# Kernel tuning notes

Hardware: AMD Instinct MI355X
Metric: run time of the kernel (lower is better)

The kernel has to match this reference:

```python
import math
import jax
import jax.numpy as jnp
from jax import lax
import numpy as np


D_MODEL = 1024
BATCH = 8
SEQ = 4096
DEPTH = 2

GRID_W = 64
CTX_LEN = 256
EPS = 1e-6
ROPE_BASE = 10000.0

BR_WIDTH = D_MODEL // 2
A_DK = 128
A_DV = 128
A_HEADS = BR_WIDTH // A_DK
A_WIDTH = A_HEADS * A_DV
A_CONV = 5
A_CHUNK = 64
B_HD = 64
B_Q_HEADS = BR_WIDTH // B_HD
B_KV_HEADS = B_Q_HEADS // 4
B_WIDTH = B_Q_HEADS * B_HD
WINDOW = 128
B_BLOCK = 128
C_HD = 128
C_HEADS = BR_WIDTH // C_HD
C_WIDTH = C_HEADS * C_HD
C_CHUNK = 64
N_BRANCH = 3

SPLIT_SIZES = (3 * A_WIDTH, A_WIDTH, 2 * A_HEADS, 2 * A_HEADS,
               B_Q_HEADS * B_HD, 2 * B_KV_HEADS * B_HD, B_WIDTH,
               3 * C_WIDTH, C_WIDTH, N_BRANCH * D_MODEL)
SPLIT_POINTS = tuple(int(v) for v in np.cumsum(SPLIT_SIZES)[:-1])
IN_WIDTH = int(sum(SPLIT_SIZES))


def rms_norm(x, w):
    xf = x.astype(jnp.float32)
    y = xf * lax.rsqrt(jnp.mean(xf * xf, axis=-1, keepdims=True) + EPS)
    return (y * w.astype(jnp.float32)).astype(x.dtype)


def l2_normalize(x):
    xf = x.astype(jnp.float32)
    return xf * lax.rsqrt(jnp.sum(xf * xf, axis=-1, keepdims=True) + EPS)


def to_heads(x, h):
    b, t, _ = x.shape
    return x.reshape(b, t, h, -1).transpose(0, 2, 1, 3)


def from_heads(x):
    b, h, t, d = x.shape
    return x.transpose(0, 2, 1, 3).reshape(b, t, h * d)


def flip_t(a):
    return jnp.flip(a, axis=2)


def rope_angles(pos, n_freq):
    inv = ROPE_BASE ** (-jnp.arange(n_freq, dtype=jnp.float32) / n_freq)
    return pos[:, None] * inv[None, :]


def apply_rot(x, ang):
    x1, x2 = jnp.split(x, 2, axis=-1)
    cos = jnp.cos(ang).astype(x.dtype)
    sin = jnp.sin(ang).astype(x.dtype)
    return jnp.concatenate([x1 * cos - x2 * sin, x1 * sin + x2 * cos], axis=-1)


def apply_axial(x, ang_r, ang_c):
    half = x.shape[-1] // 2
    return jnp.concatenate([apply_rot(x[..., :half], ang_r), apply_rot(x[..., half:], ang_c)], axis=-1)


def short_conv(x, w):
    k = w.shape[0]
    p = k // 2
    return lax.conv_general_dilated(x, w[:, None, :].astype(x.dtype), window_strides=(1,),
                                    padding=[(p, p)], dimension_numbers=('NWC', 'WIO', 'NWC'),
                                    feature_group_count=x.shape[-1])


def gated_delta_chunk(q, k, v, g, beta, s0):
    b, h, t, dk = q.shape
    dv = v.shape[-1]
    c = A_CHUNK
    n = t // c
    q = q.reshape(b, h, n, c, dk)
    k = k.reshape(b, h, n, c, dk)
    v = v.reshape(b, h, n, c, dv)
    g = jnp.cumsum(g.reshape(b, h, n, c), axis=-1)
    beta = beta.reshape(b, h, n, c)
    incl = jnp.tril(jnp.ones((c, c), dtype=bool))
    strict = jnp.tril(jnp.ones((c, c), dtype=bool), -1)
    decay = jnp.exp(jnp.where(incl, g[..., :, None] - g[..., None, :], -jnp.inf))
    kb = k * beta[..., None]
    lmat = jnp.where(strict, jnp.einsum('bhnid,bhnjd->bhnij', kb, k) * decay, 0.0)
    eye = jnp.eye(c, dtype=jnp.float32)
    tinv = lax.linalg.triangular_solve(lmat + eye, jnp.broadcast_to(eye, lmat.shape),
                                       left_side=True, lower=True)
    u = jnp.einsum('bhnij,bhnjd->bhnid', tinv, v * beta[..., None])
    w = jnp.einsum('bhnij,bhnjd->bhnid', tinv, kb * jnp.exp(g)[..., None])
    qk = jnp.einsum('bhnid,bhnjd->bhnij', q, k) * decay
    q_dec = q * jnp.exp(g)[..., None]
    g_last = g[..., -1]
    k_tail = k * jnp.exp(g_last[..., None] - g)[..., None]

    def step(state, inp):
        u_n, w_n, qk_n, qd_n, kt_n, gl_n = inp
        v_new = u_n - jnp.einsum('bhcd,bhde->bhce', w_n, state)
        o_n = jnp.einsum('bhcd,bhde->bhce', qd_n, state) + jnp.einsum('bhij,bhje->bhie', qk_n, v_new)
        state = state * jnp.exp(gl_n)[..., None, None] + jnp.einsum('bhcd,bhce->bhde', kt_n, v_new)
        return state, o_n

    mv = lambda a: jnp.moveaxis(a, 2, 0)
    s_fin, o = lax.scan(step, s0, (mv(u), mv(w), mv(qk), mv(q_dec), mv(k_tail), mv(g_last)))
    return jnp.moveaxis(o, 0, 2).reshape(b, h, t, dv), s_fin


def delta_prep(qkv, b_raw, a_raw, conv_w, a_log, dt_bias):
    qkv = jax.nn.silu(short_conv(qkv, conv_w))
    q, k, v = jnp.split(qkv, 3, axis=-1)
    q = l2_normalize(to_heads(q, A_HEADS)) * (A_DK ** -0.5)
    k = l2_normalize(to_heads(k, A_HEADS))
    v = to_heads(v, A_HEADS).astype(jnp.float32)
    beta = jax.nn.sigmoid(b_raw.astype(jnp.float32)).transpose(0, 2, 1)
    g = -jnp.exp(a_log.astype(jnp.float32))[None, :, None] * jax.nn.softplus(
        (a_raw.astype(jnp.float32) + dt_bias.astype(jnp.float32)).transpose(0, 2, 1))
    return q, k, v, beta, g


def bidir_delta(q, k, v, beta, g, s0_f, s0_b):
    h = A_HEADS
    o_f, s_f = gated_delta_chunk(q, k, v, g[:, :h], beta[:, :h], s0_f)
    o_b, s_b = gated_delta_chunk(flip_t(q), flip_t(k), flip_t(v), flip_t(g[:, h:]), flip_t(beta[:, h:]), s0_b)
    return o_f + flip_t(o_b), s_f, s_b


def gated_head_rmsnorm(o, z, w):
    o = o * lax.rsqrt(jnp.mean(o * o, axis=-1, keepdims=True) + EPS) * w.astype(jnp.float32)
    return (from_heads(o) * jax.nn.silu(z.astype(jnp.float32))).astype(z.dtype)


def window_attention(q, k, v, k_ctx, v_ctx, sink):
    b, t, hq, dh = q.shape
    hkv = k.shape[2]
    grp = hq // hkv
    blk = B_BLOCK
    nb = t // blk
    l = k_ctx.shape[1]
    scale = dh ** -0.5
    qb = q.reshape(b, nb, blk, hkv, grp, dh)
    pad = ((0, 0), (blk, blk), (0, 0), (0, 0))
    kp = jnp.pad(k, pad).reshape(b, nb + 2, blk, hkv, dh)
    vp = jnp.pad(v, pad).reshape(b, nb + 2, blk, hkv, dh)
    kw = jnp.concatenate([kp[:, :-2], kp[:, 1:-1], kp[:, 2:]], axis=2)
    vw = jnp.concatenate([vp[:, :-2], vp[:, 1:-1], vp[:, 2:]], axis=2)
    s_win = jnp.einsum('bnqhgd,bnkhd->bnhgqk', qb, kw).astype(jnp.float32) * scale
    s_ctx = jnp.einsum('bnqhgd,blhd->bnhgql', qb, k_ctx).astype(jnp.float32) * scale
    rel = jnp.arange(3 * blk)[None, :] - blk - jnp.arange(blk)[:, None]
    kpos = jnp.arange(nb)[:, None] * blk - blk + jnp.arange(3 * blk)[None, :]
    valid = (jnp.abs(rel) <= WINDOW)[None] & ((kpos >= 0) & (kpos < t))[:, None, :]
    s_win = jnp.where(valid[None, :, None, None], s_win, -jnp.inf)
    sink_s = jnp.broadcast_to(sink.astype(jnp.float32).reshape(1, 1, hkv, grp, 1, 1), s_win.shape[:-1] + (1,))
    p = jax.nn.softmax(jnp.concatenate([sink_s, s_ctx, s_win], axis=-1), axis=-1)
    p_ctx = p[..., 1:1 + l].astype(v.dtype)
    p_win = p[..., 1 + l:].astype(v.dtype)
    o = (jnp.einsum('bnhgql,blhd->bnqhgd', p_ctx, v_ctx)
         + jnp.einsum('bnhgqk,bnkhd->bnqhgd', p_win, vw))
    return o.reshape(b, t, hq * dh)


def context_attention(q, k, v, sink):
    b, l, hq, dh = q.shape
    hkv = k.shape[2]
    grp = hq // hkv
    qg = q.reshape(b, l, hkv, grp, dh)
    s = jnp.einsum('bqhgd,bkhd->bhgqk', qg, k).astype(jnp.float32) * (dh ** -0.5)
    sink_s = jnp.broadcast_to(sink.astype(jnp.float32).reshape(1, hkv, grp, 1, 1), s.shape[:-1] + (1,))
    p = jax.nn.softmax(jnp.concatenate([sink_s, s], axis=-1), axis=-1)[..., 1:]
    o = jnp.einsum('bhgqk,bkhd->bqhgd', p.astype(v.dtype), v)
    return o.reshape(b, l, hq * dh)


def retention_chunk(q, k, v, log_gamma, s0):
    b, h, t, dk = q.shape
    dv = v.shape[-1]
    c = C_CHUNK
    n = t // c
    q = q.reshape(b, h, n, c, dk)
    k = k.reshape(b, h, n, c, dk)
    v = v.reshape(b, h, n, c, dv)
    idx = jnp.arange(c, dtype=jnp.float32)
    lg = log_gamma.astype(jnp.float32)[:, None]
    incl = jnp.tril(jnp.ones((c, c), dtype=bool))
    dmask = jnp.exp(jnp.where(incl, (idx[:, None] - idx[None, :]) * lg[:, :, None], -jnp.inf))
    o_inner = jnp.einsum('bhnij,bhnje->bhnie',
                         jnp.einsum('bhnid,bhnjd->bhnij', q, k) * dmask[None, :, None], v)
    q_dec = q * jnp.exp((idx + 1.0) * lg)[None, :, None, :, None]
    k_dec = k * jnp.exp((c - 1.0 - idx) * lg)[None, :, None, :, None]
    chunk_dec = jnp.exp(c * lg)[None, :, :, None]

    def step(state, inp):
        qd_n, kd_n, v_n = inp
        o_n = jnp.einsum('bhcd,bhde->bhce', qd_n, state)
        state = state * chunk_dec + jnp.einsum('bhcd,bhce->bhde', kd_n, v_n)
        return state, o_n

    mv = lambda a: jnp.moveaxis(a, 2, 0)
    s_fin, o_cross = lax.scan(step, s0, (mv(q_dec), mv(k_dec), mv(v)))
    o = o_inner + jnp.moveaxis(o_cross, 0, 2)
    return o.reshape(b, h, t, dv), s_fin


def retention_prep(qkv, ang):
    q, k, v = jnp.split(qkv, 3, axis=-1)
    q = to_heads(q, C_HEADS).astype(jnp.float32)
    k = to_heads(k, C_HEADS).astype(jnp.float32) * (C_HD ** -0.5)
    v = to_heads(v, C_HEADS).astype(jnp.float32)
    if ang is not None:
        q = apply_rot(q, ang)
        k = apply_rot(k, ang)
    return q, k, v


def bidir_retention(q, k, v, log_gamma, s0_f, s0_b):
    h = C_HEADS
    o_f, s_f = retention_chunk(q, k, v, log_gamma[:h], s0_f)
    o_b, s_b = retention_chunk(flip_t(q), flip_t(k), flip_t(v), log_gamma[h:], s0_b)
    return o_f + flip_t(o_b), s_f, s_b


def retention_out(o, z, w):
    mu = jnp.mean(o, axis=-1, keepdims=True)
    var = jnp.mean(jnp.square(o - mu), axis=-1, keepdims=True)
    o = from_heads((o - mu) * lax.rsqrt(var + EPS)) * w.astype(jnp.float32)
    return (o * jax.nn.silu(z.astype(jnp.float32))).astype(z.dtype)


def merge_branches(y_a, y_b, y_c, logits, w_br, w_o):
    g_a, g_b, g_c = jnp.split(jax.nn.sigmoid(logits), 3, axis=-1)
    merged = g_a * (y_a @ w_br[0]) + g_b * (y_b @ w_br[1]) + g_c * (y_c @ w_br[2])
    return merged @ w_o


def setup_inputs(seed: int = 0) -> dict:
    key = jax.random.key(seed)
    ks = jax.random.split(key, 18)
    f32 = jnp.float32

    def nrm(k, shape, s):
        return jax.random.normal(k, shape, f32) * s

    x = nrm(ks[0], (BATCH, SEQ, D_MODEL), 1.0)
    c = nrm(ks[1], (BATCH, D_MODEL), 1.0)
    ctx = nrm(ks[2], (BATCH, CTX_LEN, D_MODEL), 1.0)
    c_ctx = nrm(ks[3], (D_MODEL,), 1.0)
    w_ada = nrm(ks[4], (DEPTH, D_MODEL, 3 * D_MODEL), 0.5 * D_MODEL ** -0.5)
    b_ada = nrm(ks[5], (DEPTH, 3 * D_MODEL), 0.02)
    norm_w = 1.0 + nrm(ks[6], (DEPTH, D_MODEL), 0.02)
    w_in = nrm(ks[7], (DEPTH, D_MODEL, IN_WIDTH), D_MODEL ** -0.5)
    a_conv_w = nrm(ks[8], (DEPTH, A_CONV, 3 * A_WIDTH), A_CONV ** -0.5)
    a_log = jnp.log(jax.random.uniform(ks[9], (DEPTH, 2 * A_HEADS), f32, 1.0, 16.0))
    dt = jnp.exp(jax.random.uniform(ks[10], (DEPTH, 2 * A_HEADS), f32, math.log(1e-3), math.log(1e-1)))
    a_dt_bias = dt + jnp.log(-jnp.expm1(-dt))
    a_norm_w = 1.0 + nrm(ks[11], (DEPTH, A_DV), 0.02)
    b_sink = nrm(ks[12], (DEPTH, B_Q_HEADS), 0.5)
    gam = 1.0 - 2.0 ** (-5.0 - np.arange(C_HEADS, dtype=np.float32))
    base = jnp.asarray(np.log(gam) - np.log1p(-gam), f32)
    c_decay = jnp.tile(base, 2)[None, :] + nrm(ks[13], (DEPTH, 2 * C_HEADS), 0.1)
    c_norm_w = 1.0 + nrm(ks[14], (DEPTH, C_WIDTH), 0.02)
    w_branch = nrm(ks[15], (DEPTH, N_BRANCH, BR_WIDTH, D_MODEL), BR_WIDTH ** -0.5)
    w_out = nrm(ks[16], (DEPTH, D_MODEL, D_MODEL), D_MODEL ** -0.5)
    final_norm_w = 1.0 + nrm(ks[17], (D_MODEL,), 0.02)
    return {'x': x, 'c': c, 'ctx': ctx, 'c_ctx': c_ctx, 'w_ada': w_ada, 'b_ada': b_ada,
            'norm_w': norm_w, 'w_in': w_in, 'a_conv_w': a_conv_w, 'a_log': a_log,
            'a_dt_bias': a_dt_bias, 'a_norm_w': a_norm_w, 'b_sink': b_sink, 'c_decay': c_decay,
            'c_norm_w': c_norm_w, 'w_branch': w_branch, 'w_out': w_out, 'final_norm_w': final_norm_w}


def reference(x, c, ctx, c_ctx, w_ada, b_ada, norm_w, w_in, a_conv_w, a_log, a_dt_bias, a_norm_w,
              b_sink, c_decay, c_norm_w, w_branch, w_out, final_norm_w):
    b, t, d = x.shape
    l = ctx.shape[1]
    rows_n = t // GRID_W
    rows = jnp.repeat(jnp.arange(rows_n, dtype=jnp.float32), GRID_W)
    cols = jnp.tile(jnp.arange(GRID_W, dtype=jnp.float32), rows_n)
    n_ax = B_HD // 4
    ang_r = rope_angles(rows, n_ax)[:, None, :]
    ang_c = rope_angles(cols, n_ax)[:, None, :]
    ang_ret = rope_angles(jnp.arange(t, dtype=jnp.float32), C_HD // 2)
    zeros_a = jnp.zeros((b, A_HEADS, A_DK, A_DV), jnp.float32)
    zeros_c = jnp.zeros((b, C_HEADS, C_HD, C_HD), jnp.float32)

    for layer in range(DEPTH):
        mod = jax.nn.silu(c) @ w_ada[layer] + b_ada[layer]
        shift, scale, gate = [m[:, None, :] for m in jnp.split(mod, 3, axis=-1)]
        mod_c = jax.nn.silu(c_ctx) @ w_ada[layer] + b_ada[layer]
        shift_c, scale_c, gate_c = jnp.split(mod_c, 3, axis=-1)
        h = rms_norm(x, norm_w[layer]) * (1.0 + scale) + shift
        hc = rms_norm(ctx, norm_w[layer]) * (1.0 + scale_c) + shift_c
        (a_qkv, a_z, a_beta, a_alpha, b_q, b_kv, b_z, c_qkv, c_z, merge) = jnp.split(
            h @ w_in[layer], SPLIT_POINTS, axis=-1)
        (a_qkv_c, a_z_c, a_beta_c, a_alpha_c, b_q_c, b_kv_c, b_z_c, c_qkv_c, c_z_c, merge_c) = jnp.split(
            hc @ w_in[layer], SPLIT_POINTS, axis=-1)

        qa, ka, va, beta_a, g_a = delta_prep(a_qkv, a_beta, a_alpha, a_conv_w[layer], a_log[layer], a_dt_bias[layer])
        qa_c, ka_c, va_c, beta_ac, g_ac = delta_prep(a_qkv_c, a_beta_c, a_alpha_c, a_conv_w[layer],
                                                     a_log[layer], a_dt_bias[layer])
        o_ac, s_af, s_ab = bidir_delta(qa_c, ka_c, va_c, beta_ac, g_ac, zeros_a, zeros_a)
        o_a, _, _ = bidir_delta(qa, ka, va, beta_a, g_a, s_af, s_ab)
        y_a = gated_head_rmsnorm(o_a, a_z, a_norm_w[layer]).astype(x.dtype)

        q_b = apply_axial(b_q.reshape(b, t, B_Q_HEADS, B_HD), ang_r, ang_c)
        k_b, v_b = jnp.split(b_kv.reshape(b, t, 2 * B_KV_HEADS, B_HD), 2, axis=2)
        k_b = apply_axial(k_b, ang_r, ang_c)
        q_bc = b_q_c.reshape(b, l, B_Q_HEADS, B_HD)
        k_bc, v_bc = jnp.split(b_kv_c.reshape(b, l, 2 * B_KV_HEADS, B_HD), 2, axis=2)
        y_b = (window_attention(q_b, k_b, v_b, k_bc, v_bc, b_sink[layer]) * jax.nn.silu(b_z)).astype(x.dtype)

        log_gamma = jax.nn.log_sigmoid(c_decay[layer].astype(jnp.float32))
        q_c, k_c, v_c = retention_prep(c_qkv, ang_ret)
        q_cc, k_cc, v_cc = retention_prep(c_qkv_c, None)
        o_cc, s_cf, s_cb = bidir_retention(q_cc, k_cc, v_cc, log_gamma, zeros_c, zeros_c)
        o_c, _, _ = bidir_retention(q_c, k_c, v_c, log_gamma, s_cf, s_cb)
        y_c = retention_out(o_c, c_z, c_norm_w[layer]).astype(x.dtype)

        out = merge_branches(y_a, y_b, y_c, merge, w_branch[layer], w_out[layer])
        x_new = x + gate * out

        if layer < DEPTH - 1:
            y_ac = gated_head_rmsnorm(o_ac, a_z_c, a_norm_w[layer]).astype(ctx.dtype)
            y_bc = (context_attention(q_bc, k_bc, v_bc, b_sink[layer]) * jax.nn.silu(b_z_c)).astype(ctx.dtype)
            y_cc = retention_out(o_cc, c_z_c, c_norm_w[layer]).astype(ctx.dtype)
            out_c = merge_branches(y_ac, y_bc, y_cc, merge_c, w_branch[layer], w_out[layer])
            ctx = ctx + gate_c * out_c
        x = x_new

    return rms_norm(x, final_norm_w)
```

## Files before the change

### kernel.hip

```cpp
#ifndef CPU_EMU
#include <hip/hip_runtime.h>
#include <hip/hip_cooperative_groups.h>
#include <cstdio>
#include <cstdint>
namespace cg = cooperative_groups;
#define DEVI __device__ __forceinline__
#define HD __host__ __device__ __forceinline__
#define CFENCE() asm volatile("" ::: "memory")
#define LAUNDER(x) asm volatile("" : "+v"(x))
#define SCHEDB() __builtin_amdgcn_sched_barrier(0)
#else
#define CFENCE() do {} while (0)
#define LAUNDER(x) do {} while (0)
#define SCHEDB() do {} while (0)
#include <cstring>
#include <cmath>
#include <cstdio>
#include <cstdint>
#include <cstddef>
#define DEVI inline
#define HD inline
#endif

#ifndef CPU_EMU
#define LQ __attribute__((address_space(3)))
typedef short bf16x8 __attribute__((ext_vector_type(8)));
typedef float f32x4 __attribute__((ext_vector_type(4)));
typedef short s16x4 __attribute__((ext_vector_type(4)));
typedef long long i64x2 __attribute__((ext_vector_type(2)));
typedef unsigned u32x4 __attribute__((ext_vector_type(4)));
#define MFMA16(a, b, c) __builtin_amdgcn_mfma_f32_16x16x32_bf16(a, b, c, 0, 0, 0)
#define SYNC() __syncthreads()
#define LSYNC() do { asm volatile("s_waitcnt lgkmcnt(0)" ::: "memory"); __builtin_amdgcn_s_barrier(); asm volatile("" ::: "memory"); } while (0)
#define WSYNC() __builtin_amdgcn_wave_barrier()
__device__ __forceinline__ s16x4 trread(LQ const unsigned char* p) { return __builtin_bit_cast(s16x4, __builtin_amdgcn_ds_read_tr16_b64_v4i16((LQ s16x4*)p)); }
__device__ __forceinline__ float shfl_f(float v, int src) { return __shfl(v, src, 64); }
#define RFL(x) __builtin_amdgcn_readfirstlane(x)
#define FEXP(x) __expf(x)
#else
#define LQ
using simt::bf16x8; using simt::f32x4; using simt::s16x4;
typedef long long i64x2 __attribute__((vector_size(16)));
typedef unsigned u32x4 __attribute__((vector_size(16)));
#define MFMA16(a, b, c) simt::mfma16(a, b, c)
#define SYNC() simt::syncthreads()
#define LSYNC() simt::syncthreads()
#define WSYNC() ((void)simt::shfl(0.f, 0))
inline s16x4 trread(const unsigned char* p) { return simt::tr16_b64(p); }
inline float shfl_f(float v, int src) { return simt::shfl(v, src); }
#define RFL(x) (x)
#define FEXP(x) expf(x)
#endif

#ifndef NB
#define NB 8
#endif
#ifndef SEQ
#define SEQ 4096
#endif
#ifndef CTXL
#define CTXL 256
#endif
constexpr int DM = 1024, INW = 8464, GRIDW = 64;
constexpr int ML = NB * SEQ, MC = NB * CTXL, MT = ML + MC;
constexpr int N1 = 3840;
constexpr int NZ = 1536;
constexpr int NMG = 3072;
constexpr float EPSF = 1e-6f;
constexpr int NLAYER = 2;
static_assert(MT % 256 == 0 && ML % 256 == 0, "row tiles");
constexpr int NCH_C = CTXL / 64, NCH_L = SEQ / 64, NSTEP = NCH_C + NCH_L;

typedef unsigned short bf16_t;
struct alignas(16) U4 { unsigned x, y, z, w; };
DEVI void st16l(LQ unsigned char* p, const U4& w) { u32x4 t; t[0] = w.x; t[1] = w.y; t[2] = w.z; t[3] = w.w; *(LQ u32x4*)p = t; }
DEVI U4 ld16l(LQ const unsigned char* p) { const u32x4 t = *(LQ const u32x4*)p; U4 w; w.x = t[0]; w.y = t[1]; w.z = t[2]; w.w = t[3]; return w; }

constexpr size_t MiB = 1u << 20;
constexpr size_t al1(size_t x) { return (x + MiB - 1) & ~(MiB - 1); }
constexpr size_t WS_CTL = 0;
constexpr size_t WS_MOD = 256 * 1024;
constexpr size_t WS_WAB = 512 * 1024;
constexpr size_t WS_TAX = 640 * 1024;
constexpr size_t WS_W1 = 1 * MiB;
constexpr size_t WS_WZ = WS_W1 + al1((size_t)2 * N1 * DM * 2);
constexpr size_t WS_WM = WS_WZ + al1((size_t)2 * NZ * DM * 2);
constexpr size_t WS_WB = WS_WM + al1((size_t)2 * NMG * DM * 2);
constexpr size_t WS_WO = WS_WB + al1((size_t)2 * 3 * DM * 512 * 2);
constexpr size_t WS_G = WS_WO + al1((size_t)2 * DM * DM * 2);
constexpr size_t WS_BETA = WS_G + al1((size_t)MT * 8 * 4);
constexpr size_t WS_CTX1 = WS_BETA + al1((size_t)MT * 8 * 4);
constexpr size_t WS_XN = WS_CTX1 + al1((size_t)MC * DM * 4);
constexpr size_t WS_AQKV = WS_XN + al1((size_t)MT * DM * 2);
constexpr size_t WS_CQKV = WS_AQKV + al1((size_t)MT * 1536 * 2);
constexpr size_t WS_BQ = WS_CQKV + al1((size_t)MT * 1536 * 2);
constexpr size_t WS_BKV = WS_BQ + al1((size_t)MT * 512 * 2);
constexpr size_t WS_PA = WS_BKV + al1((size_t)MT * 256 * 2);
constexpr size_t WS_PC = WS_PA + al1((size_t)MT * 512 * 2);
constexpr size_t WS_T = WS_PC + al1((size_t)MT * 512 * 2);
constexpr size_t WS_HALO = WS_T + al1((size_t)(MT / 64) * 8 * 8192);
constexpr size_t WS_GC = WS_HALO + al1((size_t)(MT / 64) * 4 * 1536 * 2);
constexpr size_t WS_TRET = WS_GC + al1((size_t)MT * 8 * 4);
constexpr size_t WS_END = WS_TRET + al1((size_t)2 * SEQ * 64 * 4);
static_assert(WS_CQKV + (size_t)MT * NMG * 2 <= WS_END, "L overlay");
static_assert(WS_END <= (size_t)512 * MiB, "workspace");

struct Params {
    const float *x, *c, *ctx, *c_ctx, *w_ada, *b_ada, *norm_w, *w_in, *a_conv_w, *a_log, *a_dt_bias, *a_norm_w, *b_sink, *c_decay, *c_norm_w, *w_branch, *w_out, *final_norm_w;
    float* out; unsigned char* ws;
    int ph_lo, ph_hi;
};

#ifdef CPU_EMU
inline float u2f(unsigned u) { float f; memcpy(&f, &u, 4); return f; }
inline unsigned f2u(float f) { unsigned u; memcpy(&u, &f, 4); return u; }
#else
DEVI float u2f(unsigned u) { return __uint_as_float(u); }
DEVI unsigned f2u(float f) { return __float_as_uint(f); }
#endif
DEVI float bf2f(bf16_t h) { return u2f((unsigned)h << 16); }
DEVI bf16_t f2bf(float f) { unsigned u = f2u(f); return (bf16_t)((u + 0x7fffu + ((u >> 16) & 1u)) >> 16); }
#ifndef CPU_EMU
typedef float f32x2_t __attribute__((ext_vector_type(2))); typedef __bf16 bf16x2_t __attribute__((ext_vector_type(2)));
__device__ __forceinline__ unsigned pk2(float lo, float hi) { const f32x2_t v = {lo, hi}; const bf16x2_t b = __builtin_convertvector(v, bf16x2_t); return __builtin_bit_cast(unsigned, b); }
#else
DEVI unsigned pk2(float lo, float hi) { return (unsigned)f2bf(lo) | ((unsigned)f2bf(hi) << 16); }
#endif
DEVI float lo16(unsigned w) { return u2f(w << 16); }
DEVI float hi16(unsigned w) { return u2f(w & 0xffff0000u); }
DEVI float sigmoidf_(float x) { return 1.0f / (1.0f + expf(-x)); }
DEVI float siluf_(float x) { return x / (1.0f + expf(-x)); }
DEVI float softplusf_(float x) { return x > 20.f ? x : log1pf(expf(x)); }
DEVI void unpack8(const U4& w, float* v) { v[0] = lo16(w.x); v[1] = hi16(w.x); v[2] = lo16(w.y); v[3] = hi16(w.y); v[4] = lo16(w.z); v[5] = hi16(w.z); v[6] = lo16(w.w); v[7] = hi16(w.w); }
DEVI U4 pack8(const float* v) { U4 w; w.x = pk2(v[0], v[1]); w.y = pk2(v[2], v[3]); w.z = pk2(v[4], v[5]); w.w = pk2(v[6], v[7]); return w; }

struct Ctx { int tid, bid, nblk; };
struct TI { long id, n; };
DEVI TI thread_info(const Ctx& c) {
    const int wave = c.tid >> 6, lane = c.tid & 63;
    return TI{((long)wave * c.nblk + c.bid) * 64 + lane, (long)c.nblk * 512};
}

struct Views {
    float *MOD, *WAB, *TAX, *TRET, *GC; bf16_t *W1, *WZ, *WM, *WB, *WO; float *G, *BETA, *CTX1; bf16_t *XN, *AQKV, *CQKV, *BQ, *BKV, *PA, *PC, *Y, *Z, *L, *MRG, *T, *HALO;
};
DEVI Views make_views(unsigned char* ws) {
    Views v;
    v.MOD = (float*)(ws + WS_MOD); v.WAB = (float*)(ws + WS_WAB); v.TAX = (float*)(ws + WS_TAX); v.TRET = (float*)(ws + WS_TRET); v.GC = (float*)(ws + WS_GC); v.W1 = (bf16_t*)(ws + WS_W1); v.WZ = (bf16_t*)(ws + WS_WZ); v.WM = (bf16_t*)(ws + WS_WM); v.WB = (bf16_t*)(ws + WS_WB); v.WO = (bf16_t*)(ws + WS_WO);
    v.G = (float*)(ws + WS_G); v.BETA = (float*)(ws + WS_BETA); v.CTX1 = (float*)(ws + WS_CTX1);
    v.XN = (bf16_t*)(ws + WS_XN); v.AQKV = (bf16_t*)(ws + WS_AQKV); v.CQKV = (bf16_t*)(ws + WS_CQKV); v.BQ = (bf16_t*)(ws + WS_BQ); v.BKV = (bf16_t*)(ws + WS_BKV);
    v.PA = (bf16_t*)(ws + WS_PA); v.PC = (bf16_t*)(ws + WS_PC); v.Y = v.AQKV; v.Z = v.CQKV; v.L = v.CQKV; v.MRG = v.XN; v.T = (bf16_t*)(ws + WS_T); v.HALO = (bf16_t*)(ws + WS_HALO);
    return v;
}

HD int map_g1(int n) { return n < 1536 ? n : (n < 2048 ? 2064 + (n - 1536) : (n < 2304 ? 2576 + (n - 2048) : 3344 + (n - 2304))); }
HD int map_z(int n) { return n < 512 ? 1536 + n : (n < 1024 ? 2832 + (n - 512) : 4880 + (n - 1024)); }

DEVI float wave_sum(float v, int lane) {
#pragma unroll
    for (int o = 32; o >= 1; o >>= 1) v += shfl_f(v, lane ^ o);
    return v;
}
template <int W> DEVI float grp_sum(float v, int lane) {
#pragma unroll
    for (int o = W / 2; o >= 1; o >>= 1) v += shfl_f(v, lane ^ o);
    return v;
}
DEVI f32x4 ldg4(const float* p) { f32x4 v; __builtin_memcpy(&v, p, 16); return v; }
DEVI void stg4(float* p, const f32x4& v) { __builtin_memcpy(p, &v, 16); }

DEVI void prep_tile(const Ctx& cx, LQ unsigned char* lds, const float* src, int ld, int srccol0, int k0, bf16_t* dst, int K, int n0) {
    LQ float* tl = (LQ float*)lds; const int tid = cx.tid;
    { const int r = tid >> 4, c4 = (tid & 15) * 4;
#pragma unroll
      for (int rr = 0; rr < 64; rr += 32) { const f32x4 w = ldg4(src + (size_t)(k0 + r + rr) * ld + srccol0 + c4);
#pragma unroll
          for (int e = 0; e < 4; ++e) tl[(r + rr) * 65 + c4 + e] = w[e]; } }
    SYNC();
    { const int n = tid >> 3, kc = (tid & 7) * 8; float a[8];
#pragma unroll
      for (int e = 0; e < 8; ++e) a[e] = tl[(kc + e) * 65 + n];
      *(U4*)(dst + (size_t)(n0 + n) * K + k0 + kc) = pack8(a); }
    SYNC();
}
DEVI void phase_prep(const Ctx& cx, const Params& p, LQ unsigned char* lds) {
    const Views v = make_views(p.ws); const TI ti = thread_info(cx);
    constexpr int T1 = (N1 / 64) * 16, TZ = (NZ / 64) * 16, TM = (NMG / 64) * 16, TB = 3 * 16 * 8, TO = 16 * 16, TL = T1 + TZ + TM + TB + TO;
    for (int t = cx.bid; t < NLAYER * TL; t += cx.nblk) {
        const int l = t / TL; int r = t % TL;
        const float* win = p.w_in + (size_t)l * DM * INW;
        if (r < T1) { const int nt = r / 16, kt = r % 16; prep_tile(cx, lds, win, INW, map_g1(nt * 64), kt * 64, v.W1 + (size_t)l * N1 * DM, DM, nt * 64); continue; } r -= T1;
        if (r < TZ) { const int nt = r / 16, kt = r % 16; prep_tile(cx, lds, win, INW, map_z(nt * 64), kt * 64, v.WZ + (size_t)l * NZ * DM, DM, nt * 64); continue; } r -= TZ;
        if (r < TM) { const int nt = r / 16, kt = r % 16; prep_tile(cx, lds, win, INW, 5392 + nt * 64, kt * 64, v.WM + (size_t)l * NMG * DM, DM, nt * 64); continue; } r -= TM;
        if (r < TB) { const int br = r / 128, r2 = r % 128, nt = r2 / 8, kt = r2 % 8; prep_tile(cx, lds, p.w_branch + ((size_t)l * 3 + br) * 512 * DM, DM, nt * 64, kt * 64, v.WB + ((size_t)l * 3 + br) * DM * 512, 512, nt * 64); continue; } r -= TB;
        { const int nt = r / 16, kt = r % 16; prep_tile(cx, lds, p.w_out + (size_t)l * DM * DM, DM, nt * 64, kt * 64, v.WO + (size_t)l * DM * DM, DM, nt * 64); }
    }
    long tb = ti.id; LAUNDER(tb);
    for (long i = tb; i < (long)NLAYER * 16 * DM; i += ti.n) { const int l = (int)(i / (16 * DM)), j = (int)((i / DM) % 16), k = (int)(i % DM); v.WAB[i] = p.w_in[((size_t)l * DM + k) * INW + 2048 + j]; }
    LAUNDER(tb);
    for (long i = tb; i < 64 * 16; i += ti.n) { const int pos = (int)(i >> 4), f = (int)(i & 15); const float ang = (float)pos * powf(10000.0f, -(float)f / 16.0f); v.TAX[i] = cosf(ang); v.TAX[1024 + i] = sinf(ang); }
    LAUNDER(tb);
    for (long i = tb; i < (long)SEQ * 64; i += ti.n) { const int pos = (int)(i >> 6), f = (int)(i & 63); const float ang = (float)pos * powf(10000.0f, -(float)f / 64.0f); v.TRET[i] = cosf(ang); v.TRET[(size_t)SEQ * 64 + i] = sinf(ang); }
    const long nmod = (long)NLAYER * (NB + 1) * 3072;
    LAUNDER(tb);
    for (long i = tb; i < nmod; i += ti.n) {
        const int l = (int)(i / ((NB + 1) * 3072)), rem = (int)(i % ((NB + 1) * 3072)), b = rem / 3072, n = rem % 3072;
        const float* cv = b < NB ? p.c + (size_t)b * DM : p.c_ctx;
        const float* w = p.w_ada + (size_t)l * DM * 3072 + n;
        float acc = 0.f;
#pragma unroll 8
        for (int k = 0; k < DM; ++k) { const float cvk = cv[k]; acc += (cvk / (1.0f + FEXP(-cvk))) * w[(size_t)k * 3072]; }
        v.MOD[i] = acc + p.b_ada[l * 3072 + n];
    }
}

DEVI const float* xrow_in(const Params& p, const Views& v, int layer, int m) {
    if (layer == 0) return m < ML ? p.x + (size_t)m * DM : p.ctx + (size_t)(m - ML) * DM;
    return m < ML ? p.out + (size_t)m * DM : v.CTX1 + (size_t)(m - ML) * DM;
}
DEVI void phase_norm(const Ctx& cx, const Params& p, int layer) {
    const Views v = make_views(p.ws);
    const int wave = RFL(cx.tid >> 6), lane = cx.tid & 63;
    const float* nw = p.norm_w + layer * DM; const float* wab = v.WAB + (size_t)layer * 16 * DM;
    for (int qd = wave * cx.nblk + cx.bid; qd < MT / 4; qd += 8 * cx.nblk) {
        f32x4 xv[4][4];
#pragma unroll
        for (int r = 0; r < 4; ++r) { const int m = 4 * qd + r; const float* xr = xrow_in(p, v, layer, m); float ss = 0.f;
#pragma unroll
            for (int j = 0; j < 4; ++j) { xv[r][j] = ldg4(xr + 256 * j + 4 * lane); ss += xv[r][j][0] * xv[r][j][0] + xv[r][j][1] * xv[r][j][1] + xv[r][j][2] * xv[r][j][2] + xv[r][j][3] * xv[r][j][3]; }
            ss = wave_sum(ss, lane);
            const float rr = 1.0f / sqrtf(ss * (1.0f / DM) + EPSF);
            const int b = m < ML ? m / SEQ : NB; const float* mod = v.MOD + ((size_t)layer * (NB + 1) + b) * 3072;
#pragma unroll
            for (int j = 0; j < 4; ++j) { const int k0 = 256 * j + 4 * lane; const f32x4 n4 = ldg4(nw + k0), s4 = ldg4(mod + 1024 + k0), h4 = ldg4(mod + k0);
#pragma unroll
                for (int e = 0; e < 4; ++e) xv[r][j][e] = xv[r][j][e] * rr * n4[e] * (1.0f + s4[e]) + h4[e];
                unsigned long long w = (unsigned long long)pk2(xv[r][j][0], xv[r][j][1]) | ((unsigned long long)pk2(xv[r][j][2], xv[r][j][3]) << 32);
                *(unsigned long long*)(v.XN + (size_t)m * DM + k0) = w; } }
        float mine[4] = {0.f, 0.f, 0.f, 0.f};
#pragma unroll 2
        for (int jj = 0; jj < 16; ++jj) { float a[4] = {0.f, 0.f, 0.f, 0.f};
#pragma unroll
            for (int j = 0; j < 4; ++j) { const f32x4 w4 = ldg4(wab + jj * DM + 256 * j + 4 * lane);
#pragma unroll
                for (int r = 0; r < 4; ++r) a[r] += xv[r][j][0] * w4[0] + xv[r][j][1] * w4[1] + xv[r][j][2] * w4[2] + xv[r][j][3] * w4[3]; }
#pragma unroll
            for (int r = 0; r < 4; ++r) { a[r] = wave_sum(a[r], lane); if (lane == jj) mine[r] = a[r]; } }
#pragma unroll
        for (int r = 0; r < 4; ++r) { const size_t m = (size_t)4 * qd + r;
            if (lane < 8) v.BETA[m * 8 + lane] = sigmoidf_(mine[r]);
            else if (lane < 16) v.G[m * 8 + lane - 8] = -expf(p.a_log[layer * 8 + lane - 8]) * softplusf_(mine[r] + p.a_dt_bias[layer * 8 + lane - 8]); }
    }
}

template <int PRB = 0> DEVI void phase_conv(const Ctx& cx, const Params& p, int layer) {
    const Views v = make_views(p.ws); const TI ti = thread_info(cx);
    const float* cw = p.a_conv_w + (size_t)layer * 5 * 1536;
    for (long it = ti.id; it < (long)(MT / 64) * 1536; it += ti.n) {
        const int gch = (int)(it / 1536), c = (int)(it % 1536);
        const bool lat = gch < ML / 64; const int ci = lat ? gch % NCH_L : (gch - ML / 64) % NCH_C; const bool first = ci == 0, last = ci == (lat ? NCH_L : NCH_C) - 1;
        bf16_t* col = v.AQKV + (size_t)gch * 64 * 1536 + c;
        const float w0 = cw[c], w1 = cw[1536 + c], w2 = cw[2 * 1536 + c], w3 = cw[3 * 1536 + c], w4 = cw[4 * 1536 + c];
        float xv[68];
        xv[0] = first ? 0.f : bf2f(v.HALO[((size_t)(gch - 1) * 4 + 2) * 1536 + c]); xv[1] = first ? 0.f : bf2f(v.HALO[((size_t)(gch - 1) * 4 + 3) * 1536 + c]);
        xv[66] = last ? 0.f : bf2f(v.HALO[((size_t)(gch + 1) * 4 + 0) * 1536 + c]); xv[67] = last ? 0.f : bf2f(v.HALO[((size_t)(gch + 1) * 4 + 1) * 1536 + c]);
#pragma unroll
        for (int t = 0; t < 64; ++t) xv[2 + t] = bf2f(col[(size_t)t * 1536]);
#pragma unroll
        for (int t = 0; t < 64; ++t) { const float y = w0 * xv[t] + w1 * xv[t + 1] + w2 * xv[t + 2] + w3 * xv[t + 3] + w4 * xv[t + 4];
            if (PRB) v.PA[((size_t)gch * 64 + t) * 512 + (c & 511)] = f2bf(y / (1.0f + FEXP(-y))); else col[(size_t)t * 1536] = f2bf(y / (1.0f + FEXP(-y))); }
    }
}

DEVI void phase_prep2(const Ctx& cx, const Params& p, int layer) {
    const Views v = make_views(p.ws);
    const int wave = RFL(cx.tid >> 6), lane = cx.tid & 63;
    for (int m = wave * cx.nblk + cx.bid; m < MT; m += 8 * cx.nblk) {
        {
            bf16_t* ptr = v.AQKV + (size_t)m * 1536 + 16 * lane; float f[16]; unpack8(*(const U4*)ptr, f); unpack8(*(const U4*)(ptr + 8), f + 8);
            float ss = 0.f;
#pragma unroll
            for (int e = 0; e < 16; ++e) ss += f[e] * f[e];
            ss = grp_sum<8>(ss, lane);
            const float sc = (1.0f / sqrtf(ss + EPSF)) * (lane < 32 ? 0.08838834764831845f : 1.0f);
#pragma unroll
            for (int e = 0; e < 16; ++e) f[e] *= sc;
            *(U4*)ptr = pack8(f); *(U4*)(ptr + 8) = pack8(f + 8);
        }
        if (m < ML && lane < 40) {
            const int t = m % SEQ, hh = lane >> 2, pu = lane & 3, half = pu >> 1, ch = pu & 1; const int pos = half == 0 ? t / GRIDW : t % GRIDW;
            bf16_t* ptr = (hh < 8 ? v.BQ + (size_t)m * 512 + hh * 64 : v.BKV + (size_t)m * 256 + (hh - 8) * 64) + half * 32 + ch * 8;
            float x1[8], x2[8]; unpack8(*(const U4*)ptr, x1); unpack8(*(const U4*)(ptr + 16), x2);
            const float* cs = v.TAX + pos * 16 + ch * 8; const float* sn = cs + 1024;
#pragma unroll
            for (int e = 0; e < 8; ++e) { const float a = x1[e], bb = x2[e]; x1[e] = a * cs[e] - bb * sn[e]; x2[e] = a * sn[e] + bb * cs[e]; }
            *(U4*)ptr = pack8(x1); *(U4*)(ptr + 16) = pack8(x2);
        }
        {
            const int which = lane >> 5, h = (lane >> 3) & 3, pu = lane & 7;
            bf16_t* ptr = v.CQKV + (size_t)m * 1536 + which * 512 + h * 128 + pu * 8;
            const float sc = which == 1 ? 0.08838834764831845f : 1.0f;
            if (m < ML) {
                float x1[8], x2[8]; unpack8(*(const U4*)ptr, x1); unpack8(*(const U4*)(ptr + 64), x2);
                const float* cs = v.TRET + (size_t)(m % SEQ) * 64 + pu * 8; const float* sn = cs + (size_t)SEQ * 64;
#pragma unroll
                for (int e = 0; e < 8; ++e) { const float a = x1[e] * sc, bb = x2[e] * sc; x1[e] = a * cs[e] - bb * sn[e]; x2[e] = a * sn[e] + bb * cs[e]; }
                *(U4*)ptr = pack8(x1); *(U4*)(ptr + 64) = pack8(x2);
            } else if (which == 1) {
                float x1[8], x2[8]; unpack8(*(const U4*)ptr, x1); unpack8(*(const U4*)(ptr + 64), x2);
#pragma unroll
                for (int e = 0; e < 8; ++e) { x1[e] *= sc; x2[e] *= sc; }
                *(U4*)ptr = pack8(x1); *(U4*)(ptr + 64) = pack8(x2);
            }
        }
    }
}

DEVI void phase_y(const Ctx& cx, const Params& p, int layer) {
    const Views v = make_views(p.ws);
    const int wave = RFL(cx.tid >> 6), lane = cx.tid & 63;
    const int mrows = layer == 0 ? MT : ML;
    for (int m = wave * cx.nblk + cx.bid; m < mrows; m += 8 * cx.nblk) {
        const int c0 = 8 * lane; float o[8], z[8], y[8];
        {   unpack8(*(const U4*)(v.PA + (size_t)m * 512 + c0), o); unpack8(*(const U4*)(v.Z + (size_t)m * 1536 + c0), z);
            float ss = 0.f;
#pragma unroll
            for (int e = 0; e < 8; ++e) ss += o[e] * o[e];
            ss = grp_sum<16>(ss, lane); const float rs = 1.0f / sqrtf(ss * (1.0f / 128.0f) + EPSF);
            const float* w = p.a_norm_w + layer * 128 + (c0 & 127);
#pragma unroll
            for (int e = 0; e < 8; ++e) y[e] = o[e] * rs * w[e] * (z[e] / (1.0f + FEXP(-z[e])));
            *(U4*)(v.Y + (size_t)m * 512 + c0) = pack8(y); }
        {   unpack8(*(const U4*)(v.BQ + (size_t)m * 512 + c0), o); unpack8(*(const U4*)(v.Z + (size_t)m * 1536 + 512 + c0), z);
#pragma unroll
            for (int e = 0; e < 8; ++e) y[e] = o[e] * (z[e] / (1.0f + FEXP(-z[e])));
            *(U4*)(v.Y + ((size_t)MT + m) * 512 + c0) = pack8(y); }
        {   unpack8(*(const U4*)(v.PC + (size_t)m * 512 + c0), o); unpack8(*(const U4*)(v.Z + (size_t)m * 1536 + 1024 + c0), z);
            float sm = 0.f;
#pragma unroll
            for (int e = 0; e < 8; ++e) sm += o[e];
            const float mu = grp_sum<16>(sm, lane) * (1.0f / 128.0f); float qv = 0.f;
#pragma unroll
            for (int e = 0; e < 8; ++e) { o[e] -= mu; qv += o[e] * o[e]; }
            const float rs = 1.0f / sqrtf(grp_sum<16>(qv, lane) * (1.0f / 128.0f) + EPSF);
            const float* w = p.c_norm_w + layer * 512 + c0;
#pragma unroll
            for (int e = 0; e < 8; ++e) y[e] = o[e] * rs * w[e] * (z[e] / (1.0f + FEXP(-z[e])));
            *(U4*)(v.Y + ((size_t)2 * MT + m) * 512 + c0) = pack8(y); }
    }
}

DEVI void phase_final(const Ctx& cx, const Params& p) {
    const int wave = RFL(cx.tid >> 6), lane = cx.tid & 63;
    for (int m = wave * cx.nblk + cx.bid; m < ML; m += 8 * cx.nblk) {
        float* xr = p.out + (size_t)m * DM; f32x4 xv[4]; float ss = 0.f;
#pragma unroll
        for (int j = 0; j < 4; ++j) { xv[j] = ldg4(xr + 256 * j + 4 * lane); ss += xv[j][0] * xv[j][0] + xv[j][1] * xv[j][1] + xv[j][2] * xv[j][2] + xv[j][3] * xv[j][3]; }
        ss = wave_sum(ss, lane);
        const float r = 1.0f / sqrtf(ss * (1.0f / DM) + EPSF);
#pragma unroll
        for (int j = 0; j < 4; ++j) { const f32x4 w4 = ldg4(p.final_norm_w + 256 * j + 4 * lane); f32x4 o4;
#pragma unroll
            for (int e = 0; e < 4; ++e) o4[e] = xv[j][e] * r * w4[e];
            stg4(xr + 256 * j + 4 * lane, o4); }
    }
}

DEVI bf16x8 ld8g(const bf16_t* p) { bf16x8 v; __builtin_memcpy(&v, p, 16); return v; }
DEVI bf16x8 ld8l(LQ const unsigned char* p) { return *(LQ const bf16x8*)p; }
DEVI bf16x8 ld44l(LQ const unsigned char* p) { i64x2 t; t[0] = *(LQ const long long*)p; t[1] = *(LQ const long long*)(p + 32); return __builtin_bit_cast(bf16x8, t); }
DEVI f32x4 ld4fl(LQ const unsigned char* p) { return *(LQ const f32x4*)p; }
DEVI bf16x8 packb(const f32x4& x0, const f32x4& x1) { u32x4 t; t[0] = pk2(x0[0], x0[1]); t[1] = pk2(x0[2], x0[3]); t[2] = pk2(x1[0], x1[1]); t[3] = pk2(x1[2], x1[3]); return __builtin_bit_cast(bf16x8, t); }
DEVI float wave_incl_scan(float v, int lane) {
#pragma unroll
    for (int d = 1; d < 64; d <<= 1) { const float t = shfl_f(v, lane - d < 0 ? 0 : lane - d); if (lane >= d) v += t; }
    return v;
}
DEVI int chain_row0(int b, int dir, int n) {
    if (n < NCH_C) { const int c = dir ? NCH_C - 1 - n : n; return ML + b * CTXL + 64 * c; }
    int c = n - NCH_C; if (dir) c = NCH_L - 1 - c; return b * SEQ + 64 * c;
}

constexpr int TM_WAVE_BYTES = 16384 + 512;
DEVI void phase_tmat(const Ctx& cx, const Params& p, LQ unsigned char* lds, int layer) {
    const Views v = make_views(p.ws);
    const int wave = RFL(cx.tid >> 6), lane = cx.tid & 63, q = lane >> 4, c = lane & 15;
    LQ unsigned char* wl = lds + wave * TM_WAVE_BYTES;
    LQ float* Am = (LQ float*)wl; LQ float* tab = (LQ float*)(wl + 16384);
    const int nitem = (MT / 64) * 8;
    for (int item = wave * cx.nblk + cx.bid; item < nitem; item += 8 * cx.nblk) {
        const int gchunk = item >> 3, h = (item >> 1) & 3, dir = item & 1; const size_t m0 = (size_t)gchunk * 64;
        { const size_t m = m0 + (dir ? 63 - lane : lane); const float g = v.G[m * 8 + dir * 4 + h], be = v.BETA[m * 8 + dir * 4 + h];
          const float gc = wave_incl_scan(g, lane); tab[lane] = gc; tab[64 + lane] = be; v.GC[m * 8 + dir * 4 + h] = gc; }
        bf16x8 fr[4][4];
#pragma unroll
        for (int t = 0; t < 4; ++t) { const int row = 16 * t + c; const size_t m = m0 + (dir ? 63 - row : row);
#pragma unroll
            for (int s2 = 0; s2 < 4; ++s2) fr[t][s2] = ld8g(v.AQKV + m * 1536 + 512 + h * 128 + 32 * s2 + 8 * q); }
        WSYNC();
#pragma unroll
        for (int it = 0; it < 4; ++it)
#pragma unroll
            for (int jt = 0; jt <= it; ++jt) {
                f32x4 acc = {0.f, 0.f, 0.f, 0.f};
#pragma unroll
                for (int s2 = 0; s2 < 4; ++s2) acc = MFMA16(fr[it][s2], fr[jt][s2], acc);
                const int col = 16 * jt + c; const float gcol = tab[col];
#pragma unroll
                for (int r = 0; r < 4; ++r) { const int row = 16 * it + 4 * q + r;
                    Am[row * 64 + col] = row > col ? tab[64 + row] * acc[r] * FEXP(tab[row] - gcol) : 0.f; }
            }
        WSYNC();
        float x[64];
#pragma unroll
        for (int i = 0; i < 64; ++i) {
            float sacc = (i == lane) ? 1.f : 0.f;
#pragma unroll
            for (int j4 = 0; j4 < (i + 3) / 4; ++j4) { const f32x4 a4 = ld4fl((LQ const unsigned char*)(Am + i * 64 + j4 * 4));
#pragma unroll
                for (int e = 0; e < 4; ++e) if (4 * j4 + e < i) sacc -= a4[e] * x[4 * j4 + e]; }
            x[i] = sacc;
        }
        WSYNC();
        LQ bf16_t* Ti = (LQ bf16_t*)wl;
#pragma unroll
        for (int i = 0; i < 64; ++i) Ti[i * 64 + lane] = f2bf(x[i]);
        WSYNC();
        bf16_t* Tg = v.T + (size_t)item * 4096;
#pragma unroll
        for (int j = 0; j < 8; ++j) { const int piece = lane + 64 * j; *(U4*)(Tg + piece * 8) = ld16l(wl + piece * 16); }
        WSYNC();
    }
}

constexpr int SC_KB = 0, SC_QB = 17408, SC_TB = 34816, SC_PB = 44032, SC_VB = 53248, SC_SC = 62464, SC_BUF = 63744;
template <int MIX, int DIR, int PF = 0> DEVI void scan_chain(const Ctx& cx, const Params& p, const Views& v, LQ unsigned char* lds, int layer, int b, int h, int half) {
    const int tid = cx.tid, wave = RFL(tid >> 6), lane = tid & 63, q = lane >> 4, c = lane & 15;
    const bool helper = wave >= 4; const int ht = tid - 256;
    const bf16_t* QKV = MIX == 0 ? v.AQKV : v.CQKV; bf16_t* PARK = MIX == 0 ? v.PA : v.PC;
    const float lgam = MIX == 1 ? -softplusf_(-p.c_decay[layer * 8 + DIR * 4 + h]) : 0.f;
    U4 kreg[4], qreg[4], treg[2], vreg[2]; float breg = 1.f, greg = 0.f, bsc = 1.f;
    auto hload = [&](int n) {
        const size_t m0 = (size_t)chain_row0(b, DIR, n);
        const bf16_t* base = QKV + m0 * 1536 + h * 128;
#pragma unroll
        for (int j = 0; j < 4; ++j) { const int piece = ht + 256 * j, row = piece >> 4, c16 = piece & 15; const int off = (DIR ? 63 - row : row) * 1536 + c16 * 8;
            kreg[j] = *(const U4*)(base + 512 + off); qreg[j] = *(const U4*)(base + off); }
        if (MIX == 0) { const bf16_t* Tg = v.T + ((size_t)(m0 / 64) * 8 + h * 2 + DIR) * 4096;
#pragma unroll
            for (int j = 0; j < 2; ++j) treg[j] = *(const U4*)(Tg + (ht + 256 * j) * 8); }
#pragma unroll
        for (int j = 0; j < 2; ++j) { const int piece = ht + 256 * j, row = piece >> 3, c8 = piece & 7; vreg[j] = *(const U4*)(base + 1024 + 64 * half + (DIR ? 63 - row : row) * 1536 + c8 * 8); }
        if (MIX == 0 && wave == 4) { const size_t m = m0 + (DIR ? 63 - ht : ht); greg = v.GC[m * 8 + DIR * 4 + h]; breg = v.BETA[m * 8 + DIR * 4 + h]; bsc = v.GC[(m0 + (DIR ? 0 : 63)) * 8 + DIR * 4 + h]; }
    };
    auto hwrite = [&](int bufi) {
        LQ unsigned char* B = lds + bufi * SC_BUF;
#pragma unroll
        for (int j = 0; j < 4; ++j) { const int piece = ht + 256 * j, row = piece >> 4, c16 = piece & 15;
            st16l(B + SC_KB + row * 272 + c16 * 16, kreg[j]); st16l(B + SC_QB + row * 272 + c16 * 16, qreg[j]); }
#pragma unroll
        for (int j = 0; j < 2; ++j) { const int piece = ht + 256 * j, row = piece >> 3, c8 = piece & 7;
            if (MIX == 0) st16l(B + SC_TB + row * 144 + c8 * 16, treg[j]);
            st16l(B + SC_VB + row * 144 + c8 * 16, vreg[j]); }
        if (wave == 4) { LQ float* sc = (LQ float*)(B + SC_SC);
            float Gc, g63;
            if (MIX == 0) { Gc = greg; g63 = bsc; } else { Gc = (float)(ht + 1) * lgam; g63 = 64.f * lgam; }
            const float Gam = FEXP(Gc);
            sc[ht] = -breg * Gam; sc[64 + ht] = Gam; sc[128 + ht] = FEXP(g63 - Gc); sc[192 + ht] = Gc; sc[256 + ht] = breg; }
    };
    auto ptile = [&](LQ unsigned char* B, int it, int jt, bool zr) {
        LQ const float* sc = (LQ const float*)(B + SC_SC);
        f32x4 acc = {0.f, 0.f, 0.f, 0.f};
#pragma unroll
        for (int s2 = 0; s2 < 4; ++s2) acc = MFMA16(ld8l(B + SC_QB + (16 * it + c) * 272 + (32 * s2 + 8 * q) * 2), ld8l(B + SC_KB + (16 * jt + c) * 272 + (32 * s2 + 8 * q) * 2), acc);
        const int col = 16 * jt + c; const float gcol = sc[192 + col];
        const f32x4 grow = ld4fl(B + SC_SC + (192 + 16 * it + 4 * q) * 4);
#pragma unroll
        for (int r = 0; r < 4; ++r) { const int row = 16 * it + 4 * q + r;
            *(LQ bf16_t*)(B + SC_PB + row * 144 + col * 2) = f2bf(row >= col ? acc[r] * FEXP(grow[r] - gcol) : 0.f);
            if (zr) *(LQ bf16_t*)(B + SC_PB + row * 144 + (col + 16) * 2) = 0; }
    };
    auto hscore = [&](int bufi) {
        LQ unsigned char* B = lds + bufi * SC_BUF;
        if (wave == 4) { ptile(B, 0, 0, true); ptile(B, 1, 1, false); }
        else if (wave == 5) { ptile(B, 1, 0, false); ptile(B, 2, 2, true); ptile(B, 3, 3, false); }
        else if (wave == 6) { ptile(B, 2, 0, false); ptile(B, 2, 1, false); ptile(B, 3, 2, false); }
        else { ptile(B, 3, 0, false); ptile(B, 3, 1, false); }
    };
    if (helper) {
        hload(0); hwrite(0); if (NSTEP > 1) hload(1);
        LSYNC();
        for (int n = 0; n < NSTEP; ++n) {
            if (!(PF & 4)) hscore(n & 1);
            LSYNC();
            if (n + 1 < NSTEP && !(PF & 16)) hwrite((n + 1) & 1);
            if (n + 2 < NSTEP && !(PF & 1)) hload(n + 2);
            LSYNC();
        }
    } else {
        f32x4 St[8];
#pragma unroll
        for (int t = 0; t < 8; ++t) St[t] = (f32x4){0.f, 0.f, 0.f, 0.f};
        const int arow = 8 * (c >> 2) + (c & 3);
        LSYNC();
        for (int n = 0; n < NSTEP; ++n) {
            LQ unsigned char* B = lds + (n & 1) * SC_BUF; LQ const float* sc = (LQ const float*)(B + SC_SC);
            f32x4 o[4], vn[4];
            if (PF & 8) { LSYNC(); LSYNC(); continue; }
            {
                bf16x8 Sb[4];
#pragma unroll
                for (int s2 = 0; s2 < 4; ++s2) Sb[s2] = packb(St[2 * s2], St[2 * s2 + 1]);
                f32x4 R[4];
                bf16x8 fq[2][4], fk[2][4];
#pragma unroll
                for (int s2 = 0; s2 < 4; ++s2) { const int off = arow * 272 + (32 * s2 + 8 * q) * 2; fq[0][s2] = ld8l(B + SC_QB + off); if (MIX == 0) fk[0][s2] = ld8l(B + SC_KB + off); }
#pragma unroll
                for (int i = 0; i < 4; ++i) {
                    if (i < 3) {
#pragma unroll
                        for (int s2 = 0; s2 < 4; ++s2) { const int off = (32 * ((i + 1) >> 1) + 4 * ((i + 1) & 1) + arow) * 272 + (32 * s2 + 8 * q) * 2; fq[(i + 1) & 1][s2] = ld8l(B + SC_QB + off); if (MIX == 0) fk[(i + 1) & 1][s2] = ld8l(B + SC_KB + off); } }
                    const int r0 = 32 * (i >> 1) + 8 * q + 4 * (i & 1);
                    const f32x4 Gm = ld4fl(B + SC_SC + (64 + r0) * 4);
                    const s16x4 vraw = trread(B + SC_VB + (r0 + (c >> 2)) * 144 + (16 * wave + 4 * (c & 3)) * 2);
                    f32x4 Vt; Vt[0] = bf2f((bf16_t)vraw[0]); Vt[1] = bf2f((bf16_t)vraw[1]); Vt[2] = bf2f((bf16_t)vraw[2]); Vt[3] = bf2f((bf16_t)vraw[3]);
                    f32x4 a4 = {0.f, 0.f, 0.f, 0.f}; if (MIX == 0) { a4 = ld4fl(B + SC_SC + r0 * 4); Vt = Vt * ld4fl(B + SC_SC + (256 + r0) * 4); }
                    f32x4 aK = {0.f, 0.f, 0.f, 0.f}, aQ = {0.f, 0.f, 0.f, 0.f};
                    SCHEDB();
#pragma unroll
                    for (int s2 = 0; s2 < 4; ++s2) { aQ = MFMA16(fq[i & 1][s2], Sb[s2], aQ); if (MIX == 0) aK = MFMA16(fk[i & 1][s2], Sb[s2], aK); }
                    SCHEDB();
                    o[i] = Gm * aQ;
                    if (MIX == 0) R[i] = Vt + a4 * aK; else vn[i] = Vt;
                }
                if (MIX == 0) {
                    bf16x8 Rb[2]; Rb[0] = packb(R[0], R[1]); Rb[1] = packb(R[2], R[3]);
                    bf16x8 tf[6];
                    tf[0] = ld8l(B + SC_TB + arow * 144 + (8 * q) * 2); tf[1] = ld8l(B + SC_TB + (4 + arow) * 144 + (8 * q) * 2);
                    tf[2] = ld8l(B + SC_TB + (32 + arow) * 144 + (8 * q) * 2); tf[3] = ld8l(B + SC_TB + (32 + arow) * 144 + (32 + 8 * q) * 2);
                    tf[4] = ld8l(B + SC_TB + (36 + arow) * 144 + (8 * q) * 2); tf[5] = ld8l(B + SC_TB + (36 + arow) * 144 + (32 + 8 * q) * 2);
                    const f32x4 z4 = {0.f, 0.f, 0.f, 0.f};
                    SCHEDB();
                    vn[0] = MFMA16(tf[0], Rb[0], z4); vn[1] = MFMA16(tf[1], Rb[0], z4);
                    vn[2] = MFMA16(tf[3], Rb[1], MFMA16(tf[2], Rb[0], z4)); vn[3] = MFMA16(tf[5], Rb[1], MFMA16(tf[4], Rb[0], z4));
                }
            }
            LSYNC();
            {
                bf16x8 vnb[2], veb[2];
                vnb[0] = packb(vn[0], vn[1]); vnb[1] = packb(vn[2], vn[3]);
                { f32x4 ve[4];
#pragma unroll
                  for (int i = 0; i < 4; ++i) ve[i] = ld4fl(B + SC_SC + (128 + 32 * (i >> 1) + 8 * q + 4 * (i & 1)) * 4) * vn[i];
                  veb[0] = packb(ve[0], ve[1]); veb[1] = packb(ve[2], ve[3]); }
                { bf16x8 pf[6];
                  pf[0] = ld8l(B + SC_PB + arow * 144 + (8 * q) * 2); pf[1] = ld8l(B + SC_PB + (4 + arow) * 144 + (8 * q) * 2);
                  pf[2] = ld8l(B + SC_PB + (32 + arow) * 144 + (8 * q) * 2); pf[3] = ld8l(B + SC_PB + (32 + arow) * 144 + (32 + 8 * q) * 2);
                  pf[4] = ld8l(B + SC_PB + (36 + arow) * 144 + (8 * q) * 2); pf[5] = ld8l(B + SC_PB + (36 + arow) * 144 + (32 + 8 * q) * 2);
                  SCHEDB();
                  o[0] = MFMA16(pf[0], vnb[0], o[0]); o[1] = MFMA16(pf[1], vnb[0], o[1]);
                  o[2] = MFMA16(pf[3], vnb[1], MFMA16(pf[2], vnb[0], o[2])); o[3] = MFMA16(pf[5], vnb[1], MFMA16(pf[4], vnb[0], o[3])); }
                const float g63 = sc[64 + 63];
#pragma unroll
                for (int tp = 0; tp < 8; tp += 4) {
                    s16x4 lo[4][2], hi[4][2];
#pragma unroll
                    for (int t = 0; t < 4; ++t)
#pragma unroll
                        for (int s2 = 0; s2 < 2; ++s2) { const int colb = (32 * ((tp + t) >> 1) + 8 * (c & 3) + 4 * ((tp + t) & 1)) * 2;
                            lo[t][s2] = trread(B + SC_KB + (32 * s2 + 8 * q + (c >> 2)) * 272 + colb);
                            hi[t][s2] = trread(B + SC_KB + (32 * s2 + 8 * q + 4 + (c >> 2)) * 272 + colb); }
                    SCHEDB();
#pragma unroll
                    for (int t = 0; t < 4; ++t) { f32x4 acc = St[tp + t] * g63;
#pragma unroll
                        for (int s2 = 0; s2 < 2; ++s2) { bf16x8 kt; kt[0] = lo[t][s2][0]; kt[1] = lo[t][s2][1]; kt[2] = lo[t][s2][2]; kt[3] = lo[t][s2][3]; kt[4] = hi[t][s2][0]; kt[5] = hi[t][s2][1]; kt[6] = hi[t][s2][2]; kt[7] = hi[t][s2][3];
                            acc = MFMA16(kt, veb[s2], acc); }
                        St[tp + t] = acc; }
                }
                const size_t m0 = (size_t)chain_row0(b, DIR, n);
#pragma unroll
                for (int i = 0; i < 4; ++i)
#pragma unroll
                    for (int r = 0; r < 4; ++r) { const int row = 32 * (i >> 1) + 8 * q + 4 * (i & 1) + r; const size_t m = m0 + (DIR ? 63 - row : row);
                        bf16_t* pp = PARK + m * 512 + h * 128 + 64 * half + 16 * wave + c;
                        if (!(PF & 2)) *pp = f2bf(DIR == 0 ? o[i][r] : bf2f(*pp) + o[i][r]); else if (o[i][r] == 12345.678f) *pp = 0; }
            }
            LSYNC();
        }
    }
}
template <int DIR, int PF = 0> DEVI void phase_scan(const Ctx& cx, const Params& p, LQ unsigned char* lds, int layer) {
    const Views v = make_views(p.ws);
    const int nitem = NB * 4 * 2;
    for (int item = cx.bid; item < nitem; item += cx.nblk) scan_chain<0, DIR, PF>(cx, p, v, lds, layer, item >> 3, (item >> 1) & 3, item & 1);
    CFENCE();
    for (int item = (cx.bid + cx.nblk - (nitem % cx.nblk)) % cx.nblk; item < nitem; item += cx.nblk) scan_chain<1, DIR, PF>(cx, p, v, lds, layer, item >> 3, (item >> 1) & 3, item & 1);
}

constexpr int AT_V = 9216, AT_BUF = 18432;
template <bool CTXQ, int PRB = 0> DEVI void attn_unit(const Ctx& cx, const Params& p, const Views& v, LQ unsigned char* lds, int layer, int b, int hkv, int blk) {
    const int tid = cx.tid, wave = RFL(tid >> 6), lane = tid & 63, q = lane >> 4, c = lane & 15;
    const int g = wave >> 1, rh = wave & 1, hq = 4 * hkv + g;
    const size_t mq0 = (CTXQ ? (size_t)ML + (size_t)b * CTXL : (size_t)b * SEQ) + 64 * blk + 32 * rh;
    bf16x8 qf[2][2];
#pragma unroll
    for (int i = 0; i < 2; ++i)
#pragma unroll
        for (int s2 = 0; s2 < 2; ++s2) qf[i][s2] = ld8g(v.BQ + (mq0 + 16 * i + c) * 512 + hq * 64 + 32 * s2 + 8 * q);
    const int wlo = CTXQ ? 0 : (2 - blk > 0 ? 2 - blk : 0), whi = CTXQ ? 0 : (NCH_L + 2 - blk < 5 ? NCH_L + 2 - blk : 5);
    const int ntile = NCH_C + (whi - wlo);
    const int lrow = tid >> 3, lpc = tid & 7;
    auto tile_row0 = [&](int j, int& tstart) -> size_t { if (j < NCH_C) { tstart = -100000; return (size_t)ML + (size_t)b * CTXL + 64 * j; } tstart = 64 * (blk - 2 + wlo + (j - NCH_C)); return (size_t)b * SEQ + tstart; };
    U4 kreg, vreg;
    auto tload = [&](int j) { int ts; const size_t r0 = tile_row0(j, ts); const bf16_t* src = v.BKV + (r0 + lrow) * 256 + hkv * 64 + lpc * 8; kreg = *(const U4*)src; vreg = *(const U4*)(src + 128); };
    auto twrite = [&](int bufi) { LQ unsigned char* B = lds + bufi * AT_BUF; st16l(B + lrow * 144 + lpc * 16, kreg); st16l(B + AT_V + lrow * 144 + lpc * 16, vreg); };
    float mrun[2], lrun[2]; f32x4 ot[4][2];
    mrun[0] = mrun[1] = p.b_sink[layer * 8 + hq]; lrun[0] = lrun[1] = 1.0f;
#pragma unroll
    for (int dt = 0; dt < 4; ++dt) { ot[dt][0] = (f32x4){0.f, 0.f, 0.f, 0.f}; ot[dt][1] = (f32x4){0.f, 0.f, 0.f, 0.f}; }
    SYNC();
    tload(0); twrite(0);
    SYNC();
    for (int j = 0; j < ntile; ++j) {
        LQ unsigned char* B = lds + (j & 1) * AT_BUF;
        if (j + 1 < ntile) tload(j + 1);
        int tstart; (void)tile_row0(j, tstart);
        f32x4 st[4][2];
#pragma unroll
        for (int kt = 0; kt < 4; ++kt) {
            const bf16x8 k0 = ld8l(B + (16 * kt + c) * 144 + (8 * q) * 2), k1 = ld8l(B + (16 * kt + c) * 144 + (32 + 8 * q) * 2);
#pragma unroll
            for (int i = 0; i < 2; ++i) { f32x4 acc = {0.f, 0.f, 0.f, 0.f}; acc = MFMA16(k0, qf[i][0], acc); acc = MFMA16(k1, qf[i][1], acc); st[kt][i] = acc * 0.125f; }
        }
        if (j >= NCH_C) {
#pragma unroll
            for (int i = 0; i < 2; ++i) { const int tq = 64 * blk + 32 * rh + 16 * i + c;
#pragma unroll
                for (int kt = 0; kt < 4; ++kt)
#pragma unroll
                    for (int r = 0; r < 4; ++r) { const int d = tstart + 16 * kt + 4 * q + r - tq; if (d > 128 || d < -128) st[kt][i][r] = -INFINITY; } }
        }
        bf16x8 pb[2][2];
#pragma unroll
        for (int i = 0; i < 2; ++i) {
            float mx = st[0][i][0];
#pragma unroll
            for (int kt = 0; kt < 4; ++kt)
#pragma unroll
                for (int r = 0; r < 4; ++r) mx = fmaxf(mx, st[kt][i][r]);
            mx = fmaxf(mx, shfl_f(mx, lane ^ 16)); mx = fmaxf(mx, shfl_f(mx, lane ^ 32));
            const float mnew = fmaxf(mrun[i], mx), alpha = FEXP(mrun[i] - mnew);
            float ls = 0.f;
#pragma unroll
            for (int kt = 0; kt < 4; ++kt)
#pragma unroll
                for (int r = 0; r < 4; ++r) { const float e = FEXP(st[kt][i][r] - mnew); st[kt][i][r] = e; ls += e; }
            ls += shfl_f(ls, lane ^ 16); ls += shfl_f(ls, lane ^ 32);
            lrun[i] = lrun[i] * alpha + ls; mrun[i] = mnew;
#pragma unroll
            for (int dt = 0; dt < 4; ++dt) ot[dt][i] = ot[dt][i] * alpha;
            pb[i][0] = packb(st[0][i], st[1][i]); pb[i][1] = packb(st[2][i], st[3][i]);
        }
#pragma unroll
        for (int dt = 0; dt < 4; ++dt)
#pragma unroll
            for (int ks = 0; ks < 2; ++ks) {
                const s16x4 lo = trread(B + AT_V + (32 * ks + 4 * q + (c >> 2)) * 144 + (16 * dt + 4 * (c & 3)) * 2);
                const s16x4 hi = trread(B + AT_V + (32 * ks + 16 + 4 * q + (c >> 2)) * 144 + (16 * dt + 4 * (c & 3)) * 2);
                bf16x8 vt; vt[0] = lo[0]; vt[1] = lo[1]; vt[2] = lo[2]; vt[3] = lo[3]; vt[4] = hi[0]; vt[5] = hi[1]; vt[6] = hi[2]; vt[7] = hi[3];
                ot[dt][0] = MFMA16(vt, pb[0][ks], ot[dt][0]); ot[dt][1] = MFMA16(vt, pb[1][ks], ot[dt][1]);
            }
        if (j + 1 < ntile) twrite((j + 1) & 1);
        SYNC();
    }
#pragma unroll
    for (int i = 0; i < 2; ++i) { const float il = 1.0f / lrun[i];
#pragma unroll
        for (int dt = 0; dt < 4; ++dt) { const f32x4 o4 = ot[dt][i] * il;
            unsigned long long w = (unsigned long long)pk2(o4[0], o4[1]) | ((unsigned long long)pk2(o4[2], o4[3]) << 32);
            *(unsigned long long*)((PRB ? v.PA : v.BQ) + (mq0 + 16 * i + c) * 512 + hq * 64 + 16 * dt + 4 * q) = w; } }
}
template <int PRB = 0> DEVI void phase_attn(const Ctx& cx, const Params& p, LQ unsigned char* lds, int layer) {
    const Views v = make_views(p.ws);
    const int nlat = NB * 2 * NCH_L, nctx = layer == 0 ? NB * 2 * NCH_C : 0;
    for (int item = cx.bid; item < nlat + nctx; item += cx.nblk) {
        if (item < nlat) attn_unit<false, PRB>(cx, p, v, lds, layer, item / (2 * NCH_L), (item / NCH_L) & 1, item % NCH_L);
        else { const int it = item - nlat; attn_unit<true, PRB>(cx, p, v, lds, layer, it / (2 * NCH_C), (it / NCH_C) & 1, it % NCH_C); }
    }
}

struct StG1 { bf16_t *AQKV, *BQ, *BKV, *CQKV, *HALO;
    DEVI void st8(int row, int col, const float* a) const {
        bf16_t* dst = col < 1536 ? AQKV + (size_t)row * 1536 + col : (col < 2048 ? BQ + (size_t)row * 512 + (col - 1536) : (col < 2304 ? BKV + (size_t)row * 256 + (col - 2048) : CQKV + (size_t)row * 1536 + (col - 2304)));
        const U4 w = pack8(a); *(U4*)dst = w;
        const int r64 = row & 63;
        if (col < 1536 && (r64 < 2 || r64 >= 62)) *(U4*)(HALO + ((size_t)(row >> 6) * 4 + (r64 < 2 ? r64 : r64 - 60)) * 1536 + col) = w; } };
struct StPlain { bf16_t* O; int ld;
    DEVI void st8(int row, int col, const float* a) const { *(U4*)(O + (size_t)row * ld + col) = pack8(a); } };
struct StMerge { const bf16_t* L; bf16_t* MRG; int br;
    DEVI void st8(int row, int col, const float* a) const {
        float lg[8], o[8]; unpack8(*(const U4*)(L + (size_t)row * NMG + br * 1024 + col), lg);
        if (br) unpack8(*(const U4*)(MRG + (size_t)row * DM + col), o); else { for (int e = 0; e < 8; ++e) o[e] = 0.f; }
        for (int e = 0; e < 8; ++e) o[e] += sigmoidf_(lg[e]) * a[e];
        *(U4*)(MRG + (size_t)row * DM + col) = pack8(o); }
    static constexpr bool HAS_LD = true;
    DEVI void ld8(int row, int col, U4& x0, U4& x1) const { x0 = *(const U4*)(L + (size_t)row * NMG + br * 1024 + col); if (br) x1 = *(const U4*)(MRG + (size_t)row * DM + col); else x1 = U4{0u, 0u, 0u, 0u}; }
    DEVI void fin8(int row, int col, const float* a, const U4& x0, const U4& x1) const {
        float lg[8], o[8]; unpack8(x0, lg); unpack8(x1, o);
        for (int e = 0; e < 8; ++e) o[e] += a[e] / (1.0f + FEXP(-lg[e]));
        *(U4*)(MRG + (size_t)row * DM + col) = pack8(o); } };
struct StMerge3 { const bf16_t* L; bf16_t* MRG;
    DEVI void st8(int row, int col, const float* a) const { const int br = col >> 10; StMerge{L, MRG, br}.st8(row - br * MT, col & 1023, a); }
    DEVI void ld8(int row, int col, U4& x0, U4& x1) const { const int br = col >> 10, r = row - br * MT, c = col & 1023; x0 = *(const U4*)(L + (size_t)r * NMG + br * 1024 + c); if (br) x1 = *(const U4*)(MRG + (size_t)r * DM + c); else x1 = U4{0u, 0u, 0u, 0u}; }
    DEVI void fin8(int row, int col, const float* a, const U4& x0, const U4& x1) const { const int br = col >> 10; StMerge{L, MRG, br}.fin8(row - br * MT, col & 1023, a, x0, x1); } };
struct StResid { const float *xlat, *xctx; float *olat, *octx; const float* mod;
    DEVI void st4(int row, int col, const float* a) const {
        const float* xi = row < ML ? xlat + (size_t)row * DM + col : xctx + (size_t)(row - ML) * DM + col;
        float* xo = row < ML ? olat + (size_t)row * DM + col : octx + (size_t)(row - ML) * DM + col;
        const int b = row < ML ? row / SEQ : NB; const float* g = mod + (size_t)b * 3072 + 2048 + col;
        for (int e = 0; e < 4; ++e) xo[e] = xi[e] + g[e] * a[e]; }
    DEVI f32x4 ldx(int row, int col) const { return ldg4(row < ML ? xlat + (size_t)row * DM + col : xctx + (size_t)(row - ML) * DM + col); }
    DEVI f32x4 ldgate(int row, int col) const { const int b = row < ML ? row / SEQ : NB; return ldg4(mod + (size_t)b * 3072 + 2048 + col); }
    DEVI void fin4(int row, int col, const f32x4& acc, const f32x4& x, const f32x4& g) const { stg4(row < ML ? olat + (size_t)row * DM + col : octx + (size_t)(row - ML) * DM + col, x + g * acc); } };

#ifndef CPU_EMU
namespace pg8 {
#define PG8_LAS __attribute__((address_space(3)))
typedef short bf16x8 __attribute__((ext_vector_type(8)));
typedef float f32x4 __attribute__((ext_vector_type(4)));
constexpr int BM = 256, BK = 64, HALF = 128, HTB = HALF * BK * 2, STAGE_BYTES = 8 * HTB, NXCD = 8, WGM = 8;
__host__ __device__ __forceinline__ int lds_byte(int r, int c) { const int st = (r >> 4) * 2 + (c >> 5), rr = r & 15, cc = c & 31, ob = rr * 64 + cc * 2; return st * 1024 + (ob ^ (((ob >> 9) & 1) << 5)); }
__host__ __device__ __forceinline__ void stage_rc(int b, int& R, int& C) { const int st = b / 1024, sb = b % 1024, swz = sb ^ (((sb >> 9) & 1) << 5); R = (st >> 1) * 16 + swz / 64; C = (st & 1) * 32 + (swz % 64) / 2; }
__host__ __device__ __forceinline__ int perm32(int rho) { const int n = rho >> 4, i = rho & 15; return 8 * (i >> 2) + 4 * n + (i & 3); }
struct Unit { int pm, pn; };
struct Gemm { const bf16_t* A; const bf16_t* Bt; int M, N, K; };
struct StaticOrder {
    int nM, nN, nwg, G, c;
    __host__ __device__ void init(int M, int N, int G_, int c_) { nM = M / BM; nN = N / BM; nwg = nM * nN; G = G_; c = c_; }
    __host__ __device__ bool next(int i, Unit& u) const {
        const long L = (long)i * G + c; if (L >= nwg) return false;
        int wgid = (int)L; { const int q = nwg / NXCD, r = nwg % NXCD, xcd = wgid % NXCD, off = wgid / NXCD; wgid = (xcd < r ? xcd * (q + 1) : r * (q + 1) + (xcd - r) * q) + off; }
        const int nig = WGM * nN, gid = wgid / nig, fm = gid * WGM, gsz = (nM - fm) < WGM ? (nM - fm) : WGM;
        u.pm = fm + ((wgid % nig) % gsz); u.pn = (wgid % nig) / gsz; return true;
    }
    __device__ __forceinline__ void a_ready(const Unit&) const {}
    __device__ __forceinline__ void done(const Unit&) const {}
};
struct BranchOrder {
    StaticOrder so;
    __host__ __device__ void init(int M, int G_, int c_) { so.init(M, 1024, G_, c_); }
    __host__ __device__ bool next(int i, Unit& u) const { Unit t; if (!so.next(i / 3, t)) return false; const int br = i % 3; u.pm = br * (MT / 256) + t.pm; u.pn = br * 4 + t.pn; return true; }
    __device__ __forceinline__ void a_ready(const Unit&) const {}
    __device__ __forceinline__ void done(const Unit&) const {}
};
template <class F> struct Epi8 {
    static constexpr bool PERM = true, AFTER_DRAIN = false; F f;
    __device__ __forceinline__ void operator()(const f32x4 (&acc)[2][2][4][2], const Unit& u, int wr, int wc, int fr, int fq) const {
        const int row0 = u.pm * BM + wr * 64 + fr, col0 = u.pn * BM + wc * 32 + 8 * fq;
#pragma unroll
        for (int ai = 0; ai < 2; ++ai)
#pragma unroll
            for (int m = 0; m < 4; ++m)
#pragma unroll
                for (int bj = 0; bj < 2; ++bj) { const f32x4 v0 = acc[ai][bj][m][0], v1 = acc[ai][bj][m][1];
                    const float a[8] = {v0[0], v0[1], v0[2], v0[3], v1[0], v1[1], v1[2], v1[3]};
                    f.st8(row0 + ai * HALF + m * 16, col0 + bj * HALF, a); }
    }
};
template <class F> struct Epi8L {
    static constexpr bool PERM = true, AFTER_DRAIN = false; F f;
    __device__ __forceinline__ void operator()(const f32x4 (&acc)[2][2][4][2], const Unit& u, int wr, int wc, int fr, int fq) const {
        const int row0 = u.pm * BM + wr * 64 + fr, col0 = u.pn * BM + wc * 32 + 8 * fq;
#pragma unroll
        for (int ai = 0; ai < 2; ++ai) {
            U4 x0[4][2], x1[4][2];
#pragma unroll
            for (int m = 0; m < 4; ++m)
#pragma unroll
                for (int bj = 0; bj < 2; ++bj) f.ld8(row0 + ai * HALF + m * 16, col0 + bj * HALF, x0[m][bj], x1[m][bj]);
#pragma unroll
            for (int m = 0; m < 4; ++m)
#pragma unroll
                for (int bj = 0; bj < 2; ++bj) { const f32x4 v0 = acc[ai][bj][m][0], v1 = acc[ai][bj][m][1];
                    const float a[8] = {v0[0], v0[1], v0[2], v0[3], v1[0], v1[1], v1[2], v1[3]};
                    f.fin8(row0 + ai * HALF + m * 16, col0 + bj * HALF, a, x0[m][bj], x1[m][bj]); }
        }
    }
};
struct SigTileStore { bf16_t* LT;
    __device__ __forceinline__ void st(const Unit& u, int slot, const float* a) const {
        float o[8];
#pragma unroll
        for (int e = 0; e < 8; ++e) o[e] = 1.0f / (1.0f + __expf(-a[e]));
        *(U4*)(LT + (((size_t)(u.pm * 12 + u.pn) * 8192 + slot) << 3)) = pack8(o); } };
template <class F> struct Epi8T {
    static constexpr bool PERM = true, AFTER_DRAIN = false; F f;
    __device__ __forceinline__ void operator()(const f32x4 (&acc)[2][2][4][2], const Unit& u, int wr, int wc, int fr, int fq) const {
        int wl = (wr * 4 + wc) * 64 + fq * 16 + fr; asm volatile("" : "+v"(wl));
#pragma unroll
        for (int ai = 0; ai < 2; ++ai)
#pragma unroll
            for (int m = 0; m < 4; ++m)
#pragma unroll
                for (int bj = 0; bj < 2; ++bj) { const f32x4 v0 = acc[ai][bj][m][0], v1 = acc[ai][bj][m][1];
                    const float a[8] = {v0[0], v0[1], v0[2], v0[3], v1[0], v1[1], v1[2], v1[3]};
                    f.st(u, ((ai * 4 + m) * 2 + bj) * 512 + wl, a); }
    }
};
struct MergeTile { const bf16_t* LT; bf16_t* SCR; bf16_t* MRG; };
struct Epi8M {
    static constexpr bool PERM = true, AFTER_DRAIN = false; MergeTile f;
    __device__ __forceinline__ void operator()(const f32x4 (&acc)[2][2][4][2], const Unit& u, int wr, int wc, int fr, int fq) const {
        const int br = u.pn >> 2, pm = u.pm - br * (MT / 256), pn = u.pn & 3;
        int wl = (wr * 4 + wc) * 64 + fq * 16 + fr; asm volatile("" : "+v"(wl));
        int row0 = pm * BM + wr * 64 + fr, col0 = pn * BM + wc * 32 + 8 * fq; asm volatile("" : "+v"(row0), "+v"(col0));
        const bf16_t* lt = f.LT + (((size_t)(pm * 12 + u.pn) * 8192) << 3);
#pragma unroll
        for (int ai = 0; ai < 2; ++ai) {
            U4 x0[4][2], x1[4][2];
#pragma unroll
            for (int m = 0; m < 4; ++m)
#pragma unroll
                for (int bj = 0; bj < 2; ++bj) { const int slot = ((ai * 4 + m) * 2 + bj) * 512 + wl;
                    x0[m][bj] = *(const U4*)(lt + ((size_t)slot << 3));
                    if (br) x1[m][bj] = *(const U4*)(f.SCR + ((size_t)slot << 3)); else x1[m][bj] = U4{0u, 0u, 0u, 0u}; }
#pragma unroll
            for (int m = 0; m < 4; ++m)
#pragma unroll
                for (int bj = 0; bj < 2; ++bj) { const f32x4 v0 = acc[ai][bj][m][0], v1 = acc[ai][bj][m][1];
                    const float a[8] = {v0[0], v0[1], v0[2], v0[3], v1[0], v1[1], v1[2], v1[3]};
                    float g[8], o[8]; unpack8(x0[m][bj], g); unpack8(x1[m][bj], o);
#pragma unroll
                    for (int e = 0; e < 8; ++e) o[e] += g[e] * a[e];
                    const int slot = ((ai * 4 + m) * 2 + bj) * 512 + wl;
                    if (br < 2) *(U4*)(f.SCR + ((size_t)slot << 3)) = pack8(o);
                    else *(U4*)(f.MRG + (size_t)(row0 + ai * HALF + m * 16) * DM + col0 + bj * HALF) = pack8(o); }
        }
    }
};
template <class F> struct Epi4L {
    static constexpr bool PERM = false, AFTER_DRAIN = false; F f;
    __device__ __forceinline__ void operator()(const f32x4 (&acc)[2][2][4][2], const Unit& u, int wr, int wc, int fr, int fq) const {
        const int row0 = u.pm * BM + wr * 64 + fr, col0 = u.pn * BM + wc * 32 + 4 * fq;
        f32x4 g[2][2];
#pragma unroll
        for (int bj = 0; bj < 2; ++bj)
#pragma unroll
            for (int n = 0; n < 2; ++n) g[bj][n] = f.ldgate(u.pm * BM, col0 + bj * HALF + n * 16);
#pragma unroll
        for (int ai = 0; ai < 2; ++ai) {
            f32x4 xr[4][2][2];
#pragma unroll
            for (int m = 0; m < 4; ++m)
#pragma unroll
                for (int bj = 0; bj < 2; ++bj)
#pragma unroll
                    for (int n = 0; n < 2; ++n) xr[m][bj][n] = f.ldx(row0 + ai * HALF + m * 16, col0 + bj * HALF + n * 16);
#pragma unroll
            for (int m = 0; m < 4; ++m)
#pragma unroll
                for (int bj = 0; bj < 2; ++bj)
#pragma unroll
                    for (int n = 0; n < 2; ++n) f.fin4(row0 + ai * HALF + m * 16, col0 + bj * HALF + n * 16, acc[ai][bj][m][n], xr[m][bj][n], g[bj][n]);
        }
    }
};
template <class F> struct Epi4 {
    static constexpr bool PERM = false, AFTER_DRAIN = false; F f;
    __device__ __forceinline__ void operator()(const f32x4 (&acc)[2][2][4][2], const Unit& u, int wr, int wc, int fr, int fq) const {
        const int row0 = u.pm * BM + wr * 64 + fr, col0 = u.pn * BM + wc * 32 + 4 * fq;
#pragma unroll
        for (int ai = 0; ai < 2; ++ai)
#pragma unroll
            for (int m = 0; m < 4; ++m)
#pragma unroll
                for (int bj = 0; bj < 2; ++bj)
#pragma unroll
                    for (int n = 0; n < 2; ++n) { const f32x4 v0 = acc[ai][bj][m][n]; const float a[4] = {v0[0], v0[1], v0[2], v0[3]};
                        f.st4(row0 + ai * HALF + m * 16, col0 + bj * HALF + n * 16, a); }
    }
};

template <class Epi, class Sched, bool ALIGN_EPI = false, bool SP2 = false>
__device__ __forceinline__ void gemm_phase(PG8_LAS unsigned char* lds, const int tid, const Gemm g, const Sched& S, const Epi& E) {
    const int wid = __builtin_amdgcn_readfirstlane(tid >> 6), lane = tid & 63, wr = wid >> 2, wc = wid & 3, fr = lane & 15, fq = lane >> 4;
    const int K = g.K, nt = K / BK;
    unsigned voffA[2], voffB[2];
#pragma unroll
    for (int i = 0; i < 2; ++i) { int R, C; stage_rc(tid * 16 + i * 8192, R, C); const int Rb = Epi::PERM ? ((R & ~31) + perm32(R & 31)) : R;
        voffA[i] = (unsigned)(R * K + C) * 2u; voffB[i] = (unsigned)(Rb * K + C) * 2u; }
    const size_t kstep = (size_t)(BK * 2);
    const size_t hstep = (size_t)HALF * K * 2;
    const size_t tstep = 2 * hstep;
    const unsigned ldsw = (unsigned)wid * 1024u;
    const int aoff = lds_byte(wr * 64 + fr, fq * 8), boff = lds_byte(wc * 32 + fr, fq * 8);
#define PG8_SA(b, h) (((b) * 2 + (h)) * HTB)
#define PG8_SB(b, h) ((4 + (b) * 2 + (h)) * HTB)
#define PG8_STAGE(bufoff, gbase, voff) do { _Pragma("unroll") for (int _i = 0; _i < 2; ++_i) \
        __builtin_amdgcn_global_load_lds((const unsigned*)((const char*)(gbase) + (voff)[_i]), (PG8_LAS unsigned*)(lds + (bufoff) + ldsw + _i * 8192), 16, 0, 0); } while (0)
#define PG8_LDA(dst, b, h) do { _Pragma("unroll") for (int m = 0; m < 4; ++m) _Pragma("unroll") for (int k = 0; k < 2; ++k) dst[m][k] = *(const PG8_LAS bf16x8*)(lds + PG8_SA(b, h) + aoff + m * 2048 + k * 1024); } while (0)
#define PG8_LDB(dst, b, h) do { _Pragma("unroll") for (int n = 0; n < 2; ++n) _Pragma("unroll") for (int k = 0; k < 2; ++k) dst[n][k] = *(const PG8_LAS bf16x8*)(lds + PG8_SB(b, h) + boff + n * 2048 + k * 1024); } while (0)
#define PG8_MMA(ai, bj, At, Bt) do { __builtin_amdgcn_s_setprio(1); _Pragma("unroll") for (int m = 0; m < 4; ++m) _Pragma("unroll") for (int n = 0; n < 2; ++n) _Pragma("unroll") for (int k = 0; k < 2; ++k) \
        acc[ai][bj][m][n] = __builtin_amdgcn_mfma_f32_16x16x32_bf16(Bt[n][k], At[m][k], acc[ai][bj][m][n], 0, 0, 0); __builtin_amdgcn_s_setprio(0); } while (0)
#define PG8_WAIT_V(n) asm volatile("s_waitcnt vmcnt(" #n ")" ::: "memory")
#define PG8_WAIT_L(n) asm volatile("s_waitcnt lgkmcnt(" #n ")" ::: "memory")
#define PG8_BAR __builtin_amdgcn_s_barrier()
#define PG8_SCHED __builtin_amdgcn_sched_barrier(0)
    Unit cur, nxt; int ui = 0;
    if (!S.next(0, cur)) return;
    f32x4 acc[2][2][4][2];
#pragma unroll
    for (int a = 0; a < 2; ++a)
#pragma unroll
        for (int b = 0; b < 2; ++b)
#pragma unroll
            for (int m = 0; m < 4; ++m)
#pragma unroll
                for (int n = 0; n < 2; ++n) acc[a][b][m][n] = (f32x4){0.f, 0.f, 0.f, 0.f};
    bf16x8 At[4][2], B0[2][2], B1[2][2];
    const char* cA = (const char*)g.A + (size_t)cur.pm * tstep; const char* cB = (const char*)g.Bt + (size_t)cur.pn * tstep;
    S.a_ready(cur);
    if constexpr (SP2) {
        PG8_STAGE(PG8_SB(0, 0), cB, voffB); PG8_STAGE(PG8_SB(0, 1), cB + hstep, voffB); PG8_STAGE(PG8_SA(0, 0), cA, voffA); PG8_STAGE(PG8_SA(0, 1), cA + hstep, voffA);
        if (wr == 1) PG8_BAR;
        PG8_WAIT_V(2); PG8_BAR;
        PG8_STAGE(PG8_SB(1, 0), cB + kstep, voffB); PG8_STAGE(PG8_SA(1, 0), cA + kstep, voffA); PG8_STAGE(PG8_SB(1, 1), cB + hstep + kstep, voffB);
        PG8_WAIT_V(6); PG8_BAR;
    } else {
        PG8_STAGE(PG8_SB(0, 0), cB, voffB); PG8_STAGE(PG8_SA(0, 0), cA, voffA); PG8_STAGE(PG8_SB(0, 1), cB + hstep, voffB); PG8_STAGE(PG8_SA(0, 1), cA + hstep, voffA);
        if (wr == 1) PG8_BAR;
        PG8_WAIT_V(4); PG8_BAR;
        PG8_STAGE(PG8_SB(1, 0), cB + kstep, voffB); PG8_STAGE(PG8_SA(1, 0), cA + kstep, voffA); PG8_STAGE(PG8_SB(1, 1), cB + hstep + kstep, voffB);
        PG8_WAIT_V(6); PG8_BAR;
    }
    for (;;) {
        const bool has_next = S.next(ui + 1, nxt);
        const char* nA = has_next ? (const char*)g.A + (size_t)nxt.pm * tstep : cA; const char* nB = has_next ? (const char*)g.Bt + (size_t)nxt.pn * tstep : cB;
        for (int t = 0; t < nt; t += 2) {
            const bool last = (t == nt - 2);
            const char* a1 = cA + (size_t)(t + 1) * kstep;
            const char* a2 = last ? nA : cA + (size_t)(t + 2) * kstep; const char* b2 = last ? nB : cB + (size_t)(t + 2) * kstep;
            const char* a3 = a2 + kstep; const char* b3 = b2 + kstep;
            if (last && has_next) S.a_ready(nxt);
            if constexpr (SP2) {
            PG8_LDB(B0, 0, 0); PG8_LDB(B1, 0, 1); PG8_SCHED; PG8_LDA(At, 0, 0); PG8_STAGE(PG8_SA(1, 1), a1 + hstep, voffA);
            PG8_WAIT_V(8); PG8_WAIT_L(0); PG8_BAR; PG8_MMA(0, 0, At, B0); PG8_MMA(0, 1, At, B1); PG8_BAR; PG8_SCHED;
            PG8_LDA(At, 0, 1); PG8_STAGE(PG8_SB(0, 0), b2, voffB); PG8_STAGE(PG8_SB(0, 1), b2 + hstep, voffB); PG8_STAGE(PG8_SA(0, 0), a2, voffA);
            PG8_WAIT_V(8); PG8_WAIT_L(0); PG8_BAR; PG8_MMA(1, 0, At, B0); PG8_MMA(1, 1, At, B1); PG8_BAR; PG8_SCHED;
            PG8_LDB(B0, 1, 0); PG8_LDB(B1, 1, 1); PG8_SCHED; PG8_LDA(At, 1, 0); PG8_STAGE(PG8_SA(0, 1), a2 + hstep, voffA);
            PG8_WAIT_V(8); PG8_WAIT_L(0); PG8_BAR; PG8_MMA(0, 0, At, B0); PG8_MMA(0, 1, At, B1); PG8_BAR; PG8_SCHED;
            PG8_LDA(At, 1, 1); PG8_STAGE(PG8_SB(1, 0), b3, voffB); PG8_STAGE(PG8_SB(1, 1), b3 + hstep, voffB); PG8_STAGE(PG8_SA(1, 0), a3, voffA);
            PG8_WAIT_V(8); PG8_WAIT_L(0); PG8_BAR; PG8_MMA(1, 0, At, B0); PG8_MMA(1, 1, At, B1); PG8_BAR; PG8_SCHED;
            } else {
            PG8_LDB(B0, 0, 0); PG8_SCHED; PG8_LDA(At, 0, 0); PG8_STAGE(PG8_SA(1, 1), a1 + hstep, voffA);
            PG8_WAIT_L(8); PG8_BAR; PG8_WAIT_L(0); PG8_MMA(0, 0, At, B0); PG8_BAR; PG8_SCHED;
            PG8_LDB(B1, 0, 1); PG8_STAGE(PG8_SB(0, 0), b2, voffB);
            PG8_BAR; PG8_WAIT_L(0); PG8_MMA(0, 1, At, B1); PG8_BAR;
            PG8_LDA(At, 0, 1); PG8_STAGE(PG8_SA(0, 0), a2, voffA);
            PG8_BAR; PG8_WAIT_L(0); PG8_MMA(1, 0, At, B0); PG8_BAR; PG8_SCHED;
            PG8_STAGE(PG8_SB(0, 1), b2 + hstep, voffB);
            PG8_WAIT_V(6); PG8_BAR; PG8_MMA(1, 1, At, B1); PG8_BAR;
            PG8_LDB(B0, 1, 0); PG8_SCHED; PG8_LDA(At, 1, 0); PG8_STAGE(PG8_SA(0, 1), a2 + hstep, voffA);
            PG8_WAIT_L(8); PG8_BAR; PG8_WAIT_L(0); PG8_MMA(0, 0, At, B0); PG8_BAR; PG8_SCHED;
            PG8_LDB(B1, 1, 1); PG8_STAGE(PG8_SB(1, 0), b3, voffB);
            PG8_BAR; PG8_WAIT_L(0); PG8_MMA(0, 1, At, B1); PG8_BAR;
            PG8_LDA(At, 1, 1); PG8_STAGE(PG8_SA(1, 0), a3, voffA);
            PG8_BAR; PG8_WAIT_L(0); PG8_MMA(1, 0, At, B0); PG8_BAR; PG8_SCHED;
            PG8_STAGE(PG8_SB(1, 1), b3 + hstep, voffB);
            PG8_WAIT_V(6); PG8_BAR; PG8_MMA(1, 1, At, B1); PG8_BAR;
            }
        }
        if constexpr (ALIGN_EPI) { if (wr == 0) PG8_BAR; }
        if constexpr (!Epi::AFTER_DRAIN) { E(acc, cur, wr, wc, fr, fq); S.done(cur); }
        if (!has_next) break;
#pragma unroll
        for (int a = 0; a < 2; ++a)
#pragma unroll
            for (int b = 0; b < 2; ++b)
#pragma unroll
                for (int m = 0; m < 4; ++m)
#pragma unroll
                    for (int n = 0; n < 2; ++n) acc[a][b][m][n] = (f32x4){0.f, 0.f, 0.f, 0.f};
        cur = nxt; cA = nA; cB = nB; ++ui;
        if constexpr (ALIGN_EPI) { if (wr == 1) PG8_BAR; }
    }
    PG8_WAIT_V(0);
    if constexpr (!ALIGN_EPI) { if (wr == 0) PG8_BAR; }
    PG8_BAR;
#undef PG8_SA
#undef PG8_SB
#undef PG8_STAGE
#undef PG8_LDA
#undef PG8_LDB
#undef PG8_MMA
#undef PG8_WAIT_V
#undef PG8_WAIT_L
#undef PG8_BAR
#undef PG8_SCHED
}
}

template <class F> __device__ __forceinline__ void run_gemm8(PG8_LAS unsigned char* lds, const Ctx& cx, const bf16_t* A, const bf16_t* Bt, int M, int N, int K, const F& f) {
    pg8::Gemm g{A, Bt, M, N, K}; pg8::StaticOrder S; S.init(M, N, cx.nblk, cx.bid);
    pg8::Epi8<F> E{f};
    pg8::gemm_phase<pg8::Epi8<F>, pg8::StaticOrder, true, true>(lds, cx.tid, g, S, E);
}
template <class F> __device__ __forceinline__ void run_gemm4(PG8_LAS unsigned char* lds, const Ctx& cx, const bf16_t* A, const bf16_t* Bt, int M, int N, int K, const F& f) {
    pg8::Gemm g{A, Bt, M, N, K}; pg8::StaticOrder S; S.init(M, N, cx.nblk, cx.bid);
    pg8::Epi4L<F> E{f};
    pg8::gemm_phase<pg8::Epi4L<F>, pg8::StaticOrder, true, true>(lds, cx.tid, g, S, E);
}
__device__ __forceinline__ void run_gemm_branches(PG8_LAS unsigned char* lds, const Ctx& cx, const bf16_t* Y, const bf16_t* WBl, int mrows, const StMerge3& f, bf16_t* scratch) {
    pg8::Gemm g{Y, WBl, 3 * MT, 3 * 1024, 512}; pg8::BranchOrder S; S.init(mrows, cx.nblk, cx.bid);
    pg8::Epi8M E{pg8::MergeTile{f.L, scratch + (size_t)cx.bid * 65536, f.MRG}};
    pg8::gemm_phase<pg8::Epi8M, pg8::BranchOrder, true, true>(lds, cx.tid, g, S, E);
}
__device__ __forceinline__ void run_gemm_logits(PG8_LAS unsigned char* lds, const Ctx& cx, const bf16_t* A, const bf16_t* Bt, int M, bf16_t* LT) {
    pg8::Gemm g{A, Bt, M, NMG, DM}; pg8::StaticOrder S; S.init(M, NMG, cx.nblk, cx.bid);
    pg8::Epi8T<pg8::SigTileStore> E{pg8::SigTileStore{LT}};
    pg8::gemm_phase<pg8::Epi8T<pg8::SigTileStore>, pg8::StaticOrder, true, true>(lds, cx.tid, g, S, E);
}
template <class F> __device__ __forceinline__ void run_gemm8L(PG8_LAS unsigned char* lds, const Ctx& cx, const bf16_t* A, const bf16_t* Bt, int M, int N, int K, const F& f) {
    pg8::Gemm g{A, Bt, M, N, K}; pg8::StaticOrder S; S.init(M, N, cx.nblk, cx.bid);
    pg8::Epi8L<F> E{f};
    pg8::gemm_phase<pg8::Epi8L<F>, pg8::StaticOrder, true, true>(lds, cx.tid, g, S, E);
}
#else
template <class F> void run_gemm8(unsigned char*, const Ctx&, const bf16_t* A, const bf16_t* Bt, int M, int N, int K, const F& f) {
#pragma omp parallel for schedule(dynamic, 8)
    for (int r = 0; r < M; ++r) for (int c0 = 0; c0 < N; c0 += 8) { float a[8];
        for (int e = 0; e < 8; ++e) { float s = 0.f; const bf16_t* ar = A + (size_t)r * K; const bf16_t* br = Bt + (size_t)(c0 + e) * K; for (int k = 0; k < K; ++k) s += bf2f(ar[k]) * bf2f(br[k]); a[e] = s; }
        f.st8(r, c0, a); }
}
inline void run_gemm_logits(unsigned char* l, const Ctx& c, const bf16_t* A, const bf16_t* Bt, int M, bf16_t* L) { run_gemm8(l, c, A, Bt, M, NMG, DM, StPlain{L, NMG}); }
inline void run_gemm_branches(unsigned char* l, const Ctx& c, const bf16_t* Y, const bf16_t* WBl, int mrows, const StMerge3& f, bf16_t*) {
    for (int br = 0; br < 3; ++br) run_gemm8(l, c, Y + (size_t)br * MT * 512, WBl + (size_t)br * DM * 512, mrows, DM, 512, StMerge{f.L, f.MRG, br}); }
template <class F> void run_gemm8L(unsigned char* l, const Ctx& c, const bf16_t* A, const bf16_t* Bt, int M, int N, int K, const F& f) { run_gemm8(l, c, A, Bt, M, N, K, f); }
template <class F> void run_gemm4(unsigned char*, const Ctx&, const bf16_t* A, const bf16_t* Bt, int M, int N, int K, const F& f) {
#pragma omp parallel for schedule(dynamic, 8)
    for (int r = 0; r < M; ++r) for (int c0 = 0; c0 < N; c0 += 4) { float a[4];
        for (int e = 0; e < 4; ++e) { float s = 0.f; const bf16_t* ar = A + (size_t)r * K; const bf16_t* br = Bt + (size_t)(c0 + e) * K; for (int k = 0; k < K; ++k) s += bf2f(ar[k]) * bf2f(br[k]); a[e] = s; }
        f.st4(r, c0, a); }
}
#endif

#ifndef PROBE_S
#define PROBE_S -1
#endif
constexpr int PPL = 12;
constexpr int NPHASE = 2 + PPL * NLAYER;
template <int PH> DEVI void run_phase_t(LQ unsigned char* lds, const Ctx& cx, const Params& p) {
    const Views v = make_views(p.ws);
    if constexpr (PH >= 100) { constexpr int layer = (PH - 100) / 10, kind = (PH - 100) % 10;
        if constexpr (kind == 0) phase_conv<0>(cx, p, layer); else if constexpr (kind == 1) phase_prep2(cx, p, layer); else phase_tmat(cx, p, lds, layer); }
    else if constexpr (PH == 0) { phase_prep(cx, p, lds); if (PROBE_S == 100) { SYNC(); phase_prep(cx, p, lds); } }
    else if constexpr (PH == NPHASE - 1) { phase_final(cx, p); }
    else {
        constexpr int layer = (PH - 1) / PPL, s = (PH - 1) % PPL;
        constexpr int mrows = layer == NLAYER - 1 ? ML : MT;
        if constexpr (s == 0) { phase_norm(cx, p, layer); if (PROBE_S == 0) phase_norm(cx, p, layer); }
        else if constexpr (s == 1) { run_gemm8(lds, cx, v.XN, v.W1 + (size_t)layer * N1 * DM, MT, N1, DM, StG1{v.AQKV, v.BQ, v.BKV, v.CQKV, v.HALO}); if (PROBE_S == 1) run_gemm8(lds, cx, v.XN, v.W1 + (size_t)layer * N1 * DM, MT, N1, DM, StG1{v.AQKV, v.BQ, v.BKV, v.CQKV, v.HALO}); }
        else if constexpr (s == 2) { if (PROBE_S == 2) phase_conv<1>(cx, p, layer); phase_conv<0>(cx, p, layer); }
        else if constexpr (s == 3) phase_prep2(cx, p, layer);
        else if constexpr (s == 4) { phase_tmat(cx, p, lds, layer); if (PROBE_S == 41) { SYNC(); phase_tmat(cx, p, lds, layer); } if (PROBE_S == 42) { phase_attn<1>(cx, p, lds, layer); SYNC(); } phase_attn<0>(cx, p, lds, layer); }
        else if constexpr (s == 5) { if (PROBE_S == 51) { phase_scan<0, 3>(cx, p, lds, layer); SYNC(); } if (PROBE_S == 52) { phase_scan<0, 2>(cx, p, lds, layer); SYNC(); } if (PROBE_S == 53) { phase_scan<0, 7>(cx, p, lds, layer); SYNC(); } if (PROBE_S == 54) { phase_scan<0, 11>(cx, p, lds, layer); SYNC(); } if (PROBE_S == 55) { phase_scan<0, 31>(cx, p, lds, layer); SYNC(); } phase_scan<0>(cx, p, lds, layer); if (PROBE_S == 5) { SYNC(); phase_scan<0>(cx, p, lds, layer); } }
        else if constexpr (s == 6) phase_scan<1>(cx, p, lds, layer);
        else if constexpr (s == 7) run_gemm8(lds, cx, v.XN, v.WZ + (size_t)layer * NZ * DM, mrows, NZ, DM, StPlain{v.Z, NZ});
        else if constexpr (s == 8) { phase_y(cx, p, layer); if (PROBE_S == 8) phase_y(cx, p, layer); }
        else if constexpr (s == 9) run_gemm_logits(lds, cx, v.XN, v.WM + (size_t)layer * NMG * DM, mrows, v.L);
        else if constexpr (s == 10) run_gemm_branches(lds, cx, v.Y, v.WB + (size_t)layer * 3 * DM * 512, mrows, StMerge3{v.L, v.MRG}, v.T);
        else run_gemm4(lds, cx, v.MRG, v.WO + (size_t)layer * DM * DM, mrows, DM, DM,
                       StResid{layer == 0 ? p.x : p.out, layer == 0 ? p.ctx : v.CTX1, p.out, v.CTX1, v.MOD + (size_t)layer * (NB + 1) * 3072});
    }
}
HD bool phase_is_gemm(int ph) { if (ph == 0 || ph == NPHASE - 1) return false; const int s = (ph - 1) % PPL; return s == 1 || s == 7 || s >= 9; }
#if PROBE_S == 200
#define PRB1 X(100)
#define PRB2 X(110)
#elif PROBE_S == 201
#define PRB1 X(101)
#define PRB2 X(111)
#elif PROBE_S == 202
#define PRB1 X(102)
#define PRB2 X(112)
#else
#define PRB1
#define PRB2
#endif
#if PROBE_S == 203
#define PZ1 X(8)
#define PZ2 X(20)
#else
#define PZ1
#define PZ2
#endif
#if PROBE_S == 204
#define PM1 X(11)
#define PM2 X(23)
#else
#define PM1
#define PM2
#endif
#if PROBE_S == 205
#define PO1 X(12)
#else
#define PO1
#endif
#if PROBE_S == 206
#define PG1 X(2)
#define PG2 X(14)
#else
#define PG1
#define PG2
#endif
#define MK_PHASE_LIST(X) X(0) X(1) PRB1 X(2) PG1 X(3) X(4) X(5) X(6) X(7) X(8) PZ1 X(9) X(10) X(11) PM1 X(12) PO1 X(13) PRB2 X(14) PG2 X(15) X(16) X(17) X(18) X(19) X(20) PZ2 X(21) X(22) X(23) PM2 X(24) X(25)
static_assert(NPHASE == 26, "phase list");
#ifdef CPU_EMU
inline void run_phase(unsigned char* lds, const Ctx& cx, const Params& p, int ph) {
    switch (ph) {
#define X(k) case k: run_phase_t<k>(lds, cx, p); break;
        MK_PHASE_LIST(X)
#undef X
    }
}
#endif

#ifndef CPU_EMU
constexpr int LDS_BYTES = 147456;
constexpr int LDS_BARST = 147392;
#define XB_TMO      128
#define XB_XCNT(j)  (256  + 64 * (j))
#define XB_XSUB(j)  (1280 + 64 * (j))
#define XB_XGEN(j)  (2304 + 64 * (j))
#define XB_TOP      3328
#define XB_TOPGEN   3392
#define XCD_BAR_WORDS 3456
#define XB_SPIN_CAP (1u << 22)
__device__ __forceinline__ unsigned xb_ld(unsigned* p)              { return __hip_atomic_load(p, __ATOMIC_RELAXED, __HIP_MEMORY_SCOPE_AGENT); }
__device__ __forceinline__ unsigned xb_add(unsigned* p, unsigned v) { return __hip_atomic_fetch_add(p, v, __ATOMIC_RELAXED, __HIP_MEMORY_SCOPE_AGENT); }
__device__ __forceinline__ unsigned xb_xcc_id() { return (unsigned)__builtin_amdgcn_s_getreg((3 << 11) | 20) & 0xFu; }
#define XB_SPIN(cond, bar) do { unsigned _sp = 0; while (cond) { __builtin_amdgcn_s_sleep(1); \
    if ((++_sp & 255u) == 0u) { if (xb_ld(&(bar)[XB_TMO])) break; if (_sp > XB_SPIN_CAP) { atomicAdd(&(bar)[XB_TMO], 1u); break; } } } } while (0)
struct XcdBarrier { unsigned* bar; unsigned x; volatile PG8_LAS unsigned* st; };
__device__ __forceinline__ void xcd_barrier_complete(unsigned* bar, unsigned x, unsigned G, unsigned& nloc, unsigned& nx) {
    unsigned sum, cnt, mine, sp = 0u;
    for (;;) {
        sum = 0u; cnt = 0u; mine = 0u;
#pragma unroll
        for (unsigned j = 0; j < 16; ++j) { const unsigned c = xb_ld(&bar[XB_XCNT(j)]); sum += c; cnt += (c > 0u) ? 1u : 0u; mine = (j == x) ? c : mine; }
        if (sum == G) break;
        __builtin_amdgcn_s_sleep(1);
        if ((++sp & 255u) == 0u) { if (xb_ld(&bar[XB_TMO])) break; if (sp > XB_SPIN_CAP) { atomicAdd(&bar[XB_TMO], 1u); break; } }
    }
    nloc = mine > 0u ? mine : 1u; nx = cnt > 0u ? cnt : 1u;
}
__device__ __forceinline__ void xcd_barrier(const XcdBarrier& b, int tid, unsigned G) {
    asm volatile("s_waitcnt vmcnt(0)" ::: "memory");
    __syncthreads();
    if (tid == 0) {
        unsigned* bar = b.bar;
        __builtin_amdgcn_s_waitcnt(0);
        unsigned nloc = b.st[0], nx = b.st[1];
        if (nloc == 0u) { xcd_barrier_complete(bar, b.x, G, nloc, nx); b.st[0] = nloc; b.st[1] = nx; }
        const unsigned old = xb_add(&bar[XB_XSUB(b.x)], 1u);
        const unsigned gen = old / nloc;
        if (old + 1u == (gen + 1u) * nloc) {
            __builtin_amdgcn_fence(__ATOMIC_RELEASE, "agent");
            asm volatile("s_waitcnt vmcnt(0)" ::: "memory");
            const unsigned og = xb_add(&bar[XB_TOP], 1u);
            const unsigned tg = og / nx;
            if (og + 1u == (tg + 1u) * nx) xb_add(&bar[XB_TOPGEN], 1u);
            else XB_SPIN(xb_ld(&bar[XB_TOPGEN]) == tg, bar);
            __builtin_amdgcn_fence(__ATOMIC_ACQUIRE, "agent");
            xb_add(&bar[XB_XGEN(b.x)], 1u);
            asm volatile("s_waitcnt vmcnt(0)" ::: "memory");
        } else {
            XB_SPIN(xb_ld(&bar[XB_XGEN(b.x)]) == gen, bar);
            __builtin_amdgcn_fence(__ATOMIC_ACQUIRE, "agent");
            asm volatile("s_waitcnt vmcnt(0)" ::: "memory");
        }
    }
    __syncthreads();
}

__global__ void __launch_bounds__(512, 2) mk_fwd(Params p) {
    extern __shared__ __attribute__((aligned(16))) unsigned char lds_raw[];
    PG8_LAS unsigned char* lds = (PG8_LAS unsigned char*)lds_raw;
    cg::grid_group grid = cg::this_grid();
    const int ph_lo = p.ph_lo, ph_hi = p.ph_hi;
    const int wave_s = __builtin_amdgcn_readfirstlane((int)threadIdx.x >> 6);
    volatile PG8_LAS unsigned* bst = (volatile PG8_LAS unsigned*)(lds + LDS_BARST);
    if (threadIdx.x < 2) bst[threadIdx.x] = 0u;
    __syncthreads();
    XcdBarrier bar; bar.bar = (unsigned*)p.ws; bar.x = xb_xcc_id(); bar.st = bst;
    if (threadIdx.x == 0) (void)xb_add(&bar.bar[XB_XCNT(bar.x)], 1u);
#define X(k) if (k >= 100 || (ph_lo <= k && k < ph_hi)) { \
        const Params* q = (const Params*)__builtin_amdgcn_kernarg_segment_ptr(); asm volatile("" : "+s"(q) :: "memory"); \
        unsigned zl = 0u; asm volatile("" : "+v"(zl)); Ctx cx; cx.tid = wave_s * 64 + (int)__builtin_amdgcn_mbcnt_hi(~0u, __builtin_amdgcn_mbcnt_lo(~0u, zl)); cx.bid = (int)blockIdx.x; cx.nblk = (int)gridDim.x; \
        asm volatile("" : "+v"(cx.tid)); asm volatile("" : "+s"(cx.bid), "+s"(cx.nblk)); \
        run_phase_t<k>(lds, cx, *q); \
        if (k >= 100 || k + 1 < ph_hi) { if (k == 0) grid.sync(); else { unsigned z0 = 0u; asm volatile("" : "+v"(z0)); const int t2 = wave_s * 64 + (int)__builtin_amdgcn_mbcnt_hi(~0u, __builtin_amdgcn_mbcnt_lo(~0u, z0)); xcd_barrier(bar, t2, gridDim.x); } } }
    MK_PHASE_LIST(X)
#undef X
}

#ifndef MK_SINGLE
#define MK_SINGLE 1
#endif
extern "C" void kernel_launch(void* const* d_in, const int* in_sizes, int n_in, void* d_out, int out_size, void* d_ws, size_t ws_size, hipStream_t stream) {
    static int grid = 0;
    if (grid == 0) {
        if (n_in != 18 || in_sizes[0] != ML * DM || out_size != ML * DM || ws_size < WS_END) { fprintf(stderr, "kernel_launch: unexpected shapes (n_in %d, in0 %d, out %d, ws %zu < %zu)\n", n_in, n_in > 0 ? in_sizes[0] : -1, out_size, ws_size, (size_t)WS_END); grid = -1; return; }
        int dev = 0, cus = 0, per_cu = 0;
        if (hipGetDevice(&dev) != hipSuccess || hipDeviceGetAttribute(&cus, hipDeviceAttributeMultiprocessorCount, dev) != hipSuccess) { grid = -1; return; }
        if (hipFuncSetAttribute((const void*)mk_fwd, hipFuncAttributeMaxDynamicSharedMemorySize, LDS_BYTES) != hipSuccess) { fprintf(stderr, "kernel_launch: hipFuncSetAttribute failed\n"); grid = -1; return; }
        if (hipOccupancyMaxActiveBlocksPerMultiprocessor(&per_cu, (const void*)mk_fwd, 512, LDS_BYTES) != hipSuccess || per_cu < 1) { fprintf(stderr, "kernel_launch: occupancy query says %d\n", per_cu); (void)hipGetLastError(); grid = -1; return; }
        grid = cus;
    }
    if (grid < 0) return;
    if (hipMemsetAsync(d_ws, 0, 16384, stream) != hipSuccess) { fprintf(stderr, "kernel_launch: memset failed\n"); return; }
    Params p{};
    const float** pp = (const float**)&p;
    for (int i = 0; i < 18; ++i) pp[i] = (const float*)d_in[i];
    p.out = (float*)d_out; p.ws = (unsigned char*)d_ws;
#if MK_SINGLE
    p.ph_lo = 0; p.ph_hi = NPHASE;
    { void* args[] = {&p}; hipError_t e = hipLaunchCooperativeKernel((const void*)mk_fwd, dim3(grid), dim3(512), args, LDS_BYTES, stream);
      if (e != hipSuccess) fprintf(stderr, "cooperative launch failed: %s\n", hipGetErrorString(e)); }
#else
    for (int ph = 0; ph < NPHASE; ++ph) {
        p.ph_lo = ph; p.ph_hi = ph + 1;
        void* args[] = {&p}; hipError_t e = hipLaunchCooperativeKernel((const void*)mk_fwd, dim3(grid), dim3(512), args, LDS_BYTES, stream);
        if (e != hipSuccess) { fprintf(stderr, "cooperative launch %d failed: %s\n", ph, hipGetErrorString(e)); break; }
    }
#endif
}
#endif
```

Before: 3.934 ms.

## Run forward and backward scan chains concurrently in one phase with separate park buffers

The forward and backward chunked scans now run in a single phase instead of two. Each direction writes to its own park buffer, with layer 0's backward results stored temporarily in the output buffer, and phase_y adds the two directions together instead of doing a read-modify-write in the scan. This removes one grid-wide barrier per layer, doubles the number of work items available to the scan phase, and skips backward park writes that the last layer never uses. It also replaces the LDS barrier between the helper and compute waves with an LDS counter handshake. Separately, weight prep for layer 1 is deferred into that layer's norm phase, and the probe scaffolding is removed. The cost is extra workspace, reuse of d_out as scratch, and a more delicate synchronisation scheme.

```diff
diff --git a/kernel.hip b/kernel.hip
--- a/kernel.hip
+++ b/kernel.hip
@@ -36,6 +36,10 @@
 __device__ __forceinline__ s16x4 trread(LQ const unsigned char* p) { return __builtin_bit_cast(s16x4, __builtin_amdgcn_ds_read_tr16_b64_v4i16((LQ s16x4*)p)); }
 __device__ __forceinline__ float shfl_f(float v, int src) { return __shfl(v, src, 64); }
 #define RFL(x) __builtin_amdgcn_readfirstlane(x)
+#define SPIN_YIELD() __builtin_amdgcn_s_sleep(1)
+#define LDSWAIT() asm volatile("s_waitcnt lgkmcnt(0)" ::: "memory")
+__device__ __forceinline__ void lds_inc(LQ unsigned* p) { (void)__hip_atomic_fetch_add(p, 1u, __ATOMIC_RELAXED, __HIP_MEMORY_SCOPE_WORKGROUP); }
+__device__ __forceinline__ unsigned lds_peek(LQ unsigned* p) { return __hip_atomic_load(p, __ATOMIC_RELAXED, __HIP_MEMORY_SCOPE_WORKGROUP); }
 #define FEXP(x) __expf(x)
 #else
 #define LQ
@@ -49,6 +53,10 @@
 inline s16x4 trread(const unsigned char* p) { return simt::tr16_b64(p); }
 inline float shfl_f(float v, int src) { return simt::shfl(v, src); }
 #define RFL(x) (x)
+#define SPIN_YIELD() simt::yield_()
+#define LDSWAIT() do {} while (0)
+inline void lds_inc(unsigned* p) { *(volatile unsigned*)p += 1u; }
+inline unsigned lds_peek(unsigned* p) { return *(volatile unsigned*)p; }
 #define FEXP(x) expf(x)
 #endif
 
@@ -83,26 +91,30 @@
 constexpr size_t WS_WAB = 512 * 1024;
 constexpr size_t WS_TAX = 640 * 1024;
 constexpr size_t WS_W1 = 1 * MiB;
-constexpr size_t WS_WZ = WS_W1 + al1((size_t)2 * N1 * DM * 2);
-constexpr size_t WS_WM = WS_WZ + al1((size_t)2 * NZ * DM * 2);
-constexpr size_t WS_WB = WS_WM + al1((size_t)2 * NMG * DM * 2);
-constexpr size_t WS_WO = WS_WB + al1((size_t)2 * 3 * DM * 512 * 2);
-constexpr size_t WS_G = WS_WO + al1((size_t)2 * DM * DM * 2);
+constexpr size_t WS_WZ = WS_W1 + al1((size_t)N1 * DM * 2);
+constexpr size_t WS_WM = WS_WZ + al1((size_t)NZ * DM * 2);
+constexpr size_t WS_WB = WS_WM + al1((size_t)NMG * DM * 2);
+constexpr size_t WS_WO = WS_WB + al1((size_t)3 * DM * 512 * 2);
+constexpr size_t WS_G = WS_WO + al1((size_t)DM * DM * 2);
 constexpr size_t WS_BETA = WS_G + al1((size_t)MT * 8 * 4);
 constexpr size_t WS_CTX1 = WS_BETA + al1((size_t)MT * 8 * 4);
 constexpr size_t WS_XN = WS_CTX1 + al1((size_t)MC * DM * 4);
 constexpr size_t WS_AQKV = WS_XN + al1((size_t)MT * DM * 2);
 constexpr size_t WS_CQKV = WS_AQKV + al1((size_t)MT * 1536 * 2);
 constexpr size_t WS_BQ = WS_CQKV + al1((size_t)MT * 1536 * 2);
-constexpr size_t WS_BKV = WS_BQ + al1((size_t)MT * 512 * 2);
-constexpr size_t WS_PA = WS_BKV + al1((size_t)MT * 256 * 2);
+constexpr size_t WS_PA = WS_BQ + al1((size_t)MT * 512 * 2);
 constexpr size_t WS_PC = WS_PA + al1((size_t)MT * 512 * 2);
 constexpr size_t WS_T = WS_PC + al1((size_t)MT * 512 * 2);
-constexpr size_t WS_HALO = WS_T + al1((size_t)(MT / 64) * 8 * 8192);
-constexpr size_t WS_GC = WS_HALO + al1((size_t)(MT / 64) * 4 * 1536 * 2);
+constexpr size_t WS_GC = WS_T + al1((size_t)(MT / 64) * 8 * 8192);
 constexpr size_t WS_TRET = WS_GC + al1((size_t)MT * 8 * 4);
-constexpr size_t WS_END = WS_TRET + al1((size_t)2 * SEQ * 64 * 4);
-static_assert(WS_CQKV + (size_t)MT * NMG * 2 <= WS_END, "L overlay");
+constexpr size_t WS_BKV = WS_TRET + al1((size_t)2 * SEQ * 64 * 4);
+constexpr size_t WS_HALO = WS_BKV + al1((size_t)MT * 256 * 2);
+constexpr size_t WS_END = WS_HALO + al1((size_t)(MT / 64) * 4 * 1536 * 2);
+constexpr size_t WS_PB1 = WS_BKV;
+static_assert(WS_PB1 + (size_t)2 * ML * 512 * 2 <= (size_t)512 * MiB, "layer-1 backward parks");
+static_assert((size_t)2 * MT * 512 * 2 <= (size_t)ML * DM * 4, "layer-0 backward parks in d_out");
+static_assert(WS_CQKV + (size_t)MT * NMG * 2 <= WS_T, "gate tile overlay");
+
 static_assert(WS_END <= (size_t)512 * MiB, "workspace");
 
 struct Params {
@@ -143,13 +155,15 @@
 
 struct Views {
     float *MOD, *WAB, *TAX, *TRET, *GC; bf16_t *W1, *WZ, *WM, *WB, *WO; float *G, *BETA, *CTX1; bf16_t *XN, *AQKV, *CQKV, *BQ, *BKV, *PA, *PC, *Y, *Z, *L, *MRG, *T, *HALO;
+    bf16_t *PAb[2], *PCb[2];
 };
-DEVI Views make_views(unsigned char* ws) {
+DEVI Views make_views(unsigned char* ws, float* outbuf = nullptr) {
     Views v;
     v.MOD = (float*)(ws + WS_MOD); v.WAB = (float*)(ws + WS_WAB); v.TAX = (float*)(ws + WS_TAX); v.TRET = (float*)(ws + WS_TRET); v.GC = (float*)(ws + WS_GC); v.W1 = (bf16_t*)(ws + WS_W1); v.WZ = (bf16_t*)(ws + WS_WZ); v.WM = (bf16_t*)(ws + WS_WM); v.WB = (bf16_t*)(ws + WS_WB); v.WO = (bf16_t*)(ws + WS_WO);
     v.G = (float*)(ws + WS_G); v.BETA = (float*)(ws + WS_BETA); v.CTX1 = (float*)(ws + WS_CTX1);
     v.XN = (bf16_t*)(ws + WS_XN); v.AQKV = (bf16_t*)(ws + WS_AQKV); v.CQKV = (bf16_t*)(ws + WS_CQKV); v.BQ = (bf16_t*)(ws + WS_BQ); v.BKV = (bf16_t*)(ws + WS_BKV);
     v.PA = (bf16_t*)(ws + WS_PA); v.PC = (bf16_t*)(ws + WS_PC); v.Y = v.AQKV; v.Z = v.CQKV; v.L = v.CQKV; v.MRG = v.XN; v.T = (bf16_t*)(ws + WS_T); v.HALO = (bf16_t*)(ws + WS_HALO);
+    v.PAb[0] = (bf16_t*)outbuf; v.PCb[0] = (bf16_t*)outbuf + (size_t)MT * 512; v.PAb[1] = (bf16_t*)(ws + WS_PB1); v.PCb[1] = (bf16_t*)(ws + WS_PB1) + (size_t)ML * 512;
     return v;
 }
 
@@ -183,18 +197,22 @@
       *(U4*)(dst + (size_t)(n0 + n) * K + k0 + kc) = pack8(a); }
     SYNC();
 }
+DEVI void phase_prep_w(const Ctx& cx, const Params& p, LQ unsigned char* lds, int l) {
+    const Views v = make_views(p.ws);
+    constexpr int T1 = (N1 / 64) * 16, TZ = (NZ / 64) * 16, TM = (NMG / 64) * 16, TB = 3 * 16 * 8, TO = 16 * 16, TL = T1 + TZ + TM + TB + TO;
+    for (int t = cx.bid; t < TL; t += cx.nblk) {
+        int r = t;
+        const float* win = p.w_in + (size_t)l * DM * INW;
+        if (r < T1) { const int nt = r / 16, kt = r % 16; prep_tile(cx, lds, win, INW, map_g1(nt * 64), kt * 64, v.W1, DM, nt * 64); continue; } r -= T1;
+        if (r < TZ) { const int nt = r / 16, kt = r % 16; prep_tile(cx, lds, win, INW, map_z(nt * 64), kt * 64, v.WZ, DM, nt * 64); continue; } r -= TZ;
+        if (r < TM) { const int nt = r / 16, kt = r % 16; prep_tile(cx, lds, win, INW, 5392 + nt * 64, kt * 64, v.WM, DM, nt * 64); continue; } r -= TM;
+        if (r < TB) { const int br = r / 128, r2 = r % 128, nt = r2 / 8, kt = r2 % 8; prep_tile(cx, lds, p.w_branch + ((size_t)l * 3 + br) * 512 * DM, DM, nt * 64, kt * 64, v.WB + (size_t)br * DM * 512, 512, nt * 64); continue; } r -= TB;
+        { const int nt = r / 16, kt = r % 16; prep_tile(cx, lds, p.w_out + (size_t)l * DM * DM, DM, nt * 64, kt * 64, v.WO, DM, nt * 64); }
+    }
+}
 DEVI void phase_prep(const Ctx& cx, const Params& p, LQ unsigned char* lds) {
     const Views v = make_views(p.ws); const TI ti = thread_info(cx);
-    constexpr int T1 = (N1 / 64) * 16, TZ = (NZ / 64) * 16, TM = (NMG / 64) * 16, TB = 3 * 16 * 8, TO = 16 * 16, TL = T1 + TZ + TM + TB + TO;
-    for (int t = cx.bid; t < NLAYER * TL; t += cx.nblk) {
-        const int l = t / TL; int r = t % TL;
-        const float* win = p.w_in + (size_t)l * DM * INW;
-        if (r < T1) { const int nt = r / 16, kt = r % 16; prep_tile(cx, lds, win, INW, map_g1(nt * 64), kt * 64, v.W1 + (size_t)l * N1 * DM, DM, nt * 64); continue; } r -= T1;
-        if (r < TZ) { const int nt = r / 16, kt = r % 16; prep_tile(cx, lds, win, INW, map_z(nt * 64), kt * 64, v.WZ + (size_t)l * NZ * DM, DM, nt * 64); continue; } r -= TZ;
-        if (r < TM) { const int nt = r / 16, kt = r % 16; prep_tile(cx, lds, win, INW, 5392 + nt * 64, kt * 64, v.WM + (size_t)l * NMG * DM, DM, nt * 64); continue; } r -= TM;
-        if (r < TB) { const int br = r / 128, r2 = r % 128, nt = r2 / 8, kt = r2 % 8; prep_tile(cx, lds, p.w_branch + ((size_t)l * 3 + br) * 512 * DM, DM, nt * 64, kt * 64, v.WB + ((size_t)l * 3 + br) * DM * 512, 512, nt * 64); continue; } r -= TB;
-        { const int nt = r / 16, kt = r % 16; prep_tile(cx, lds, p.w_out + (size_t)l * DM * DM, DM, nt * 64, kt * 64, v.WO + (size_t)l * DM * DM, DM, nt * 64); }
-    }
+    phase_prep_w(cx, p, lds, 0);
     long tb = ti.id; LAUNDER(tb);
     for (long i = tb; i < (long)NLAYER * 16 * DM; i += ti.n) { const int l = (int)(i / (16 * DM)), j = (int)((i / DM) % 16), k = (int)(i % DM); v.WAB[i] = p.w_in[((size_t)l * DM + k) * INW + 2048 + j]; }
     LAUNDER(tb);
@@ -317,12 +335,15 @@
 }
 
 DEVI void phase_y(const Ctx& cx, const Params& p, int layer) {
-    const Views v = make_views(p.ws);
+    const Views v = make_views(p.ws, p.out);
     const int wave = RFL(cx.tid >> 6), lane = cx.tid & 63;
     const int mrows = layer == 0 ? MT : ML;
     for (int m = wave * cx.nblk + cx.bid; m < mrows; m += 8 * cx.nblk) {
         const int c0 = 8 * lane; float o[8], z[8], y[8];
-        {   unpack8(*(const U4*)(v.PA + (size_t)m * 512 + c0), o); unpack8(*(const U4*)(v.Z + (size_t)m * 1536 + c0), z);
+        {   unpack8(*(const U4*)(v.PA + (size_t)m * 512 + c0), o); unpack8(*(const U4*)(v.PAb[layer] + (size_t)m * 512 + c0), z);
+#pragma unroll
+            for (int e = 0; e < 8; ++e) o[e] += z[e];
+            unpack8(*(const U4*)(v.Z + (size_t)m * 1536 + c0), z);
             float ss = 0.f;
 #pragma unroll
             for (int e = 0; e < 8; ++e) ss += o[e] * o[e];
@@ -335,7 +356,10 @@
 #pragma unroll
             for (int e = 0; e < 8; ++e) y[e] = o[e] * (z[e] / (1.0f + FEXP(-z[e])));
             *(U4*)(v.Y + ((size_t)MT + m) * 512 + c0) = pack8(y); }
-        {   unpack8(*(const U4*)(v.PC + (size_t)m * 512 + c0), o); unpack8(*(const U4*)(v.Z + (size_t)m * 1536 + 1024 + c0), z);
+        {   unpack8(*(const U4*)(v.PC + (size_t)m * 512 + c0), o); unpack8(*(const U4*)(v.PCb[layer] + (size_t)m * 512 + c0), z);
+#pragma unroll
+            for (int e = 0; e < 8; ++e) o[e] += z[e];
+            unpack8(*(const U4*)(v.Z + (size_t)m * 1536 + 1024 + c0), z);
             float sm = 0.f;
 #pragma unroll
             for (int e = 0; e < 8; ++e) sm += o[e];
@@ -434,24 +458,25 @@
 }
 
 constexpr int SC_KB = 0, SC_QB = 17408, SC_TB = 34816, SC_PB = 44032, SC_VB = 53248, SC_SC = 62464, SC_BUF = 63744;
-template <int MIX, int DIR, int PF = 0> DEVI void scan_chain(const Ctx& cx, const Params& p, const Views& v, LQ unsigned char* lds, int layer, int b, int h, int half) {
+template <int MIX, int PF = 0> DEVI void scan_chain(const Ctx& cx, const Params& p, const Views& v, LQ unsigned char* lds, int layer, const int DIR, int b, int h, int half) {
     const int tid = cx.tid, wave = RFL(tid >> 6), lane = tid & 63, q = lane >> 4, c = lane & 15;
     const bool helper = wave >= 4; const int ht = tid - 256;
-    const bf16_t* QKV = MIX == 0 ? v.AQKV : v.CQKV; bf16_t* PARK = MIX == 0 ? v.PA : v.PC;
+    const bf16_t* QKV = MIX == 0 ? v.AQKV : v.CQKV; bf16_t* PARK = DIR == 0 ? (MIX == 0 ? v.PA : v.PC) : (MIX == 0 ? v.PAb[layer] : v.PCb[layer]);
+    const int rx = DIR ? 63 : 0;
     const float lgam = MIX == 1 ? -softplusf_(-p.c_decay[layer * 8 + DIR * 4 + h]) : 0.f;
     U4 kreg[4], qreg[4], treg[2], vreg[2]; float breg = 1.f, greg = 0.f, bsc = 1.f;
     auto hload = [&](int n) {
         const size_t m0 = (size_t)chain_row0(b, DIR, n);
         const bf16_t* base = QKV + m0 * 1536 + h * 128;
 #pragma unroll
-        for (int j = 0; j < 4; ++j) { const int piece = ht + 256 * j, row = piece >> 4, c16 = piece & 15; const int off = (DIR ? 63 - row : row) * 1536 + c16 * 8;
+        for (int j = 0; j < 4; ++j) { const int piece = ht + 256 * j, row = piece >> 4, c16 = piece & 15; const int off = (row ^ rx) * 1536 + c16 * 8;
             kreg[j] = *(const U4*)(base + 512 + off); qreg[j] = *(const U4*)(base + off); }
         if (MIX == 0) { const bf16_t* Tg = v.T + ((size_t)(m0 / 64) * 8 + h * 2 + DIR) * 4096;
 #pragma unroll
             for (int j = 0; j < 2; ++j) treg[j] = *(const U4*)(Tg + (ht + 256 * j) * 8); }
 #pragma unroll
-        for (int j = 0; j < 2; ++j) { const int piece = ht + 256 * j, row = piece >> 3, c8 = piece & 7; vreg[j] = *(const U4*)(base + 1024 + 64 * half + (DIR ? 63 - row : row) * 1536 + c8 * 8); }
-        if (MIX == 0 && wave == 4) { const size_t m = m0 + (DIR ? 63 - ht : ht); greg = v.GC[m * 8 + DIR * 4 + h]; breg = v.BETA[m * 8 + DIR * 4 + h]; bsc = v.GC[(m0 + (DIR ? 0 : 63)) * 8 + DIR * 4 + h]; }
+        for (int j = 0; j < 2; ++j) { const int piece = ht + 256 * j, row = piece >> 3, c8 = piece & 7; vreg[j] = *(const U4*)(base + 1024 + 64 * half + (row ^ rx) * 1536 + c8 * 8); }
+        if (MIX == 0 && wave == 4) { const size_t m = m0 + (ht ^ rx); greg = v.GC[m * 8 + DIR * 4 + h]; breg = v.BETA[m * 8 + DIR * 4 + h]; bsc = v.GC[(m0 + (63 ^ rx)) * 8 + DIR * 4 + h]; }
     };
     auto hwrite = [&](int bufi) {
         LQ unsigned char* B = lds + bufi * SC_BUF;
@@ -487,13 +512,16 @@
         else if (wave == 6) { ptile(B, 2, 0, false); ptile(B, 2, 1, false); ptile(B, 3, 2, false); }
         else { ptile(B, 3, 0, false); ptile(B, 3, 1, false); }
     };
+    LQ unsigned* hcnt = (LQ unsigned*)(lds + 2 * SC_BUF);
+    if (tid == 256) *hcnt = 0u;
+    LSYNC();
     if (helper) {
-        hload(0); hwrite(0); if (NSTEP > 1) hload(1);
+        unsigned htarget = 0u;
+        auto hmeet = [&]() { LDSWAIT(); WSYNC(); htarget += 4u; if (lane == 0) lds_inc(hcnt); while (lds_peek(hcnt) < htarget) SPIN_YIELD(); CFENCE(); };
+        hload(0); hwrite(0); hmeet(); hscore(0); if (NSTEP > 1) hload(1);
         LSYNC();
         for (int n = 0; n < NSTEP; ++n) {
-            if (!(PF & 4)) hscore(n & 1);
-            LSYNC();
-            if (n + 1 < NSTEP && !(PF & 16)) hwrite((n + 1) & 1);
+            if (n + 1 < NSTEP) { hwrite((n + 1) & 1); hmeet(); hscore((n + 1) & 1); }
             if (n + 2 < NSTEP && !(PF & 1)) hload(n + 2);
             LSYNC();
         }
@@ -506,7 +534,7 @@
         for (int n = 0; n < NSTEP; ++n) {
             LQ unsigned char* B = lds + (n & 1) * SC_BUF; LQ const float* sc = (LQ const float*)(B + SC_SC);
             f32x4 o[4], vn[4];
-            if (PF & 8) { LSYNC(); LSYNC(); continue; }
+            if (PF & 8) { LSYNC(); continue; }
             {
                 bf16x8 Sb[4];
 #pragma unroll
@@ -545,7 +573,6 @@
                     vn[2] = MFMA16(tf[3], Rb[1], MFMA16(tf[2], Rb[0], z4)); vn[3] = MFMA16(tf[5], Rb[1], MFMA16(tf[4], Rb[0], z4));
                 }
             }
-            LSYNC();
             {
                 bf16x8 vnb[2], veb[2];
                 vnb[0] = packb(vn[0], vn[1]); vnb[1] = packb(vn[2], vn[3]);
@@ -579,23 +606,24 @@
                         St[tp + t] = acc; }
                 }
                 const size_t m0 = (size_t)chain_row0(b, DIR, n);
+                if (!(DIR == 1 && layer == NLAYER - 1 && n < NCH_C))
 #pragma unroll
                 for (int i = 0; i < 4; ++i)
 #pragma unroll
-                    for (int r = 0; r < 4; ++r) { const int row = 32 * (i >> 1) + 8 * q + 4 * (i & 1) + r; const size_t m = m0 + (DIR ? 63 - row : row);
+                    for (int r = 0; r < 4; ++r) { const int row = 32 * (i >> 1) + 8 * q + 4 * (i & 1) + r; const size_t m = m0 + (row ^ rx);
                         bf16_t* pp = PARK + m * 512 + h * 128 + 64 * half + 16 * wave + c;
-                        if (!(PF & 2)) *pp = f2bf(DIR == 0 ? o[i][r] : bf2f(*pp) + o[i][r]); else if (o[i][r] == 12345.678f) *pp = 0; }
+                        if (!(PF & 2)) *pp = f2bf(o[i][r]); else if (o[i][r] == 12345.678f) *pp = 0; }
             }
             LSYNC();
         }
     }
 }
-template <int DIR, int PF = 0> DEVI void phase_scan(const Ctx& cx, const Params& p, LQ unsigned char* lds, int layer) {
-    const Views v = make_views(p.ws);
-    const int nitem = NB * 4 * 2;
-    for (int item = cx.bid; item < nitem; item += cx.nblk) scan_chain<0, DIR, PF>(cx, p, v, lds, layer, item >> 3, (item >> 1) & 3, item & 1);
+template <int PF = 0> DEVI void phase_scan(const Ctx& cx, const Params& p, LQ unsigned char* lds, int layer) {
+    const Views v = make_views(p.ws, p.out);
+    const int nitem = 2 * NB * 4 * 2;
+    for (int item = cx.bid; item < nitem; item += cx.nblk) scan_chain<0, PF>(cx, p, v, lds, layer, item / (8 * NB), (item >> 3) % NB, (item >> 1) & 3, item & 1);
     CFENCE();
-    for (int item = (cx.bid + cx.nblk - (nitem % cx.nblk)) % cx.nblk; item < nitem; item += cx.nblk) scan_chain<1, DIR, PF>(cx, p, v, lds, layer, item >> 3, (item >> 1) & 3, item & 1);
+    for (int item = (cx.bid + cx.nblk - (nitem % cx.nblk)) % cx.nblk; item < nitem; item += cx.nblk) scan_chain<1, PF>(cx, p, v, lds, layer, item / (8 * NB), (item >> 3) % NB, (item >> 1) & 3, item & 1);
 }
 
 constexpr int AT_V = 9216, AT_BUF = 18432;
@@ -1048,74 +1076,34 @@
 #ifndef PROBE_S
 #define PROBE_S -1
 #endif
-constexpr int PPL = 12;
+constexpr int PPL = 11;
 constexpr int NPHASE = 2 + PPL * NLAYER;
 template <int PH> DEVI void run_phase_t(LQ unsigned char* lds, const Ctx& cx, const Params& p) {
-    const Views v = make_views(p.ws);
+    const Views v = make_views(p.ws, p.out);
     if constexpr (PH >= 100) { constexpr int layer = (PH - 100) / 10, kind = (PH - 100) % 10;
         if constexpr (kind == 0) phase_conv<0>(cx, p, layer); else if constexpr (kind == 1) phase_prep2(cx, p, layer); else phase_tmat(cx, p, lds, layer); }
-    else if constexpr (PH == 0) { phase_prep(cx, p, lds); if (PROBE_S == 100) { SYNC(); phase_prep(cx, p, lds); } }
+    else if constexpr (PH == 0) { phase_prep(cx, p, lds); }
     else if constexpr (PH == NPHASE - 1) { phase_final(cx, p); }
     else {
         constexpr int layer = (PH - 1) / PPL, s = (PH - 1) % PPL;
         constexpr int mrows = layer == NLAYER - 1 ? ML : MT;
-        if constexpr (s == 0) { phase_norm(cx, p, layer); if (PROBE_S == 0) phase_norm(cx, p, layer); }
-        else if constexpr (s == 1) { run_gemm8(lds, cx, v.XN, v.W1 + (size_t)layer * N1 * DM, MT, N1, DM, StG1{v.AQKV, v.BQ, v.BKV, v.CQKV, v.HALO}); if (PROBE_S == 1) run_gemm8(lds, cx, v.XN, v.W1 + (size_t)layer * N1 * DM, MT, N1, DM, StG1{v.AQKV, v.BQ, v.BKV, v.CQKV, v.HALO}); }
-        else if constexpr (s == 2) { if (PROBE_S == 2) phase_conv<1>(cx, p, layer); phase_conv<0>(cx, p, layer); }
+        if constexpr (s == 0) { phase_norm(cx, p, layer); if constexpr (layer > 0) { SYNC(); phase_prep_w(cx, p, lds, layer); } }
+        else if constexpr (s == 1) run_gemm8(lds, cx, v.XN, v.W1, MT, N1, DM, StG1{v.AQKV, v.BQ, v.BKV, v.CQKV, v.HALO});
+        else if constexpr (s == 2) phase_conv<0>(cx, p, layer);
         else if constexpr (s == 3) phase_prep2(cx, p, layer);
-        else if constexpr (s == 4) { phase_tmat(cx, p, lds, layer); if (PROBE_S == 41) { SYNC(); phase_tmat(cx, p, lds, layer); } if (PROBE_S == 42) { phase_attn<1>(cx, p, lds, layer); SYNC(); } phase_attn<0>(cx, p, lds, layer); }
-        else if constexpr (s == 5) { if (PROBE_S == 51) { phase_scan<0, 3>(cx, p, lds, layer); SYNC(); } if (PROBE_S == 52) { phase_scan<0, 2>(cx, p, lds, layer); SYNC(); } if (PROBE_S == 53) { phase_scan<0, 7>(cx, p, lds, layer); SYNC(); } if (PROBE_S == 54) { phase_scan<0, 11>(cx, p, lds, layer); SYNC(); } if (PROBE_S == 55) { phase_scan<0, 31>(cx, p, lds, layer); SYNC(); } phase_scan<0>(cx, p, lds, layer); if (PROBE_S == 5) { SYNC(); phase_scan<0>(cx, p, lds, layer); } }
-        else if constexpr (s == 6) phase_scan<1>(cx, p, lds, layer);
-        else if constexpr (s == 7) run_gemm8(lds, cx, v.XN, v.WZ + (size_t)layer * NZ * DM, mrows, NZ, DM, StPlain{v.Z, NZ});
-        else if constexpr (s == 8) { phase_y(cx, p, layer); if (PROBE_S == 8) phase_y(cx, p, layer); }
-        else if constexpr (s == 9) run_gemm_logits(lds, cx, v.XN, v.WM + (size_t)layer * NMG * DM, mrows, v.L);
-        else if constexpr (s == 10) run_gemm_branches(lds, cx, v.Y, v.WB + (size_t)layer * 3 * DM * 512, mrows, StMerge3{v.L, v.MRG}, v.T);
-        else run_gemm4(lds, cx, v.MRG, v.WO + (size_t)layer * DM * DM, mrows, DM, DM,
+        else if constexpr (s == 4) { phase_tmat(cx, p, lds, layer); phase_attn<0>(cx, p, lds, layer); }
+        else if constexpr (s == 5) phase_scan<0>(cx, p, lds, layer);
+        else if constexpr (s == 6) run_gemm8(lds, cx, v.XN, v.WZ, mrows, NZ, DM, StPlain{v.Z, NZ});
+        else if constexpr (s == 7) phase_y(cx, p, layer);
+        else if constexpr (s == 8) run_gemm_logits(lds, cx, v.XN, v.WM, mrows, v.L);
+        else if constexpr (s == 9) run_gemm_branches(lds, cx, v.Y, v.WB, mrows, StMerge3{v.L, v.MRG}, v.T);
+        else run_gemm4(lds, cx, v.MRG, v.WO, mrows, DM, DM,
                        StResid{layer == 0 ? p.x : p.out, layer == 0 ? p.ctx : v.CTX1, p.out, v.CTX1, v.MOD + (size_t)layer * (NB + 1) * 3072});
     }
 }
-HD bool phase_is_gemm(int ph) { if (ph == 0 || ph == NPHASE - 1) return false; const int s = (ph - 1) % PPL; return s == 1 || s == 7 || s >= 9; }
-#if PROBE_S == 200
-#define PRB1 X(100)
-#define PRB2 X(110)
-#elif PROBE_S == 201
-#define PRB1 X(101)
-#define PRB2 X(111)
-#elif PROBE_S == 202
-#define PRB1 X(102)
-#define PRB2 X(112)
-#else
-#define PRB1
-#define PRB2
-#endif
-#if PROBE_S == 203
-#define PZ1 X(8)
-#define PZ2 X(20)
-#else
-#define PZ1
-#define PZ2
-#endif
-#if PROBE_S == 204
-#define PM1 X(11)
-#define PM2 X(23)
-#else
-#define PM1
-#define PM2
-#endif
-#if PROBE_S == 205
-#define PO1 X(12)
-#else
-#define PO1
-#endif
-#if PROBE_S == 206
-#define PG1 X(2)
-#define PG2 X(14)
-#else
-#define PG1
-#define PG2
-#endif
-#define MK_PHASE_LIST(X) X(0) X(1) PRB1 X(2) PG1 X(3) X(4) X(5) X(6) X(7) X(8) PZ1 X(9) X(10) X(11) PM1 X(12) PO1 X(13) PRB2 X(14) PG2 X(15) X(16) X(17) X(18) X(19) X(20) PZ2 X(21) X(22) X(23) PM2 X(24) X(25)
-static_assert(NPHASE == 26, "phase list");
+HD bool phase_is_gemm(int ph) { if (ph == 0 || ph == NPHASE - 1) return false; const int s = (ph - 1) % PPL; return s == 1 || s == 6 || s >= 8; }
+#define MK_PHASE_LIST(X) X(0) X(1) X(2) X(3) X(4) X(5) X(6) X(7) X(8) X(9) X(10) X(11) X(12) X(13) X(14) X(15) X(16) X(17) X(18) X(19) X(20) X(21) X(22) X(23)
+static_assert(NPHASE == 24, "phase list");
 #ifdef CPU_EMU
 inline void run_phase(unsigned char* lds, const Ctx& cx, const Params& p, int ph) {
     switch (ph) {
@@ -1184,6 +1172,18 @@
     __syncthreads();
 }
 
+__device__ __forceinline__ void load_args(Params& pl, const Params& p) {
+#if defined(__HIP_DEVICE_COMPILE__)
+    const __attribute__((address_space(4))) unsigned long long* q4 = (const __attribute__((address_space(4))) unsigned long long*)__builtin_amdgcn_kernarg_segment_ptr();
+    asm volatile("" : "+s"(q4) :: "memory");
+    unsigned long long w[sizeof(Params) / 8];
+#pragma unroll
+    for (int i = 0; i < (int)(sizeof(Params) / 8); ++i) w[i] = q4[i];
+    __builtin_memcpy(&pl, w, sizeof(Params));
+#else
+    pl = p;
+#endif
+}
 __global__ void __launch_bounds__(512, 2) mk_fwd(Params p) {
     extern __shared__ __attribute__((aligned(16))) unsigned char lds_raw[];
     PG8_LAS unsigned char* lds = (PG8_LAS unsigned char*)lds_raw;
@@ -1196,10 +1196,10 @@
     XcdBarrier bar; bar.bar = (unsigned*)p.ws; bar.x = xb_xcc_id(); bar.st = bst;
     if (threadIdx.x == 0) (void)xb_add(&bar.bar[XB_XCNT(bar.x)], 1u);
 #define X(k) if (k >= 100 || (ph_lo <= k && k < ph_hi)) { \
-        const Params* q = (const Params*)__builtin_amdgcn_kernarg_segment_ptr(); asm volatile("" : "+s"(q) :: "memory"); \
+        Params pl; load_args(pl, p); \
         unsigned zl = 0u; asm volatile("" : "+v"(zl)); Ctx cx; cx.tid = wave_s * 64 + (int)__builtin_amdgcn_mbcnt_hi(~0u, __builtin_amdgcn_mbcnt_lo(~0u, zl)); cx.bid = (int)blockIdx.x; cx.nblk = (int)gridDim.x; \
         asm volatile("" : "+v"(cx.tid)); asm volatile("" : "+s"(cx.bid), "+s"(cx.nblk)); \
-        run_phase_t<k>(lds, cx, *q); \
+        run_phase_t<k>(lds, cx, pl); \
         if (k >= 100 || k + 1 < ph_hi) { if (k == 0) grid.sync(); else { unsigned z0 = 0u; asm volatile("" : "+v"(z0)); const int t2 = wave_s * 64 + (int)__builtin_amdgcn_mbcnt_hi(~0u, __builtin_amdgcn_mbcnt_lo(~0u, z0)); xcd_barrier(bar, t2, gridDim.x); } } }
     MK_PHASE_LIST(X)
 #undef X
@@ -1211,7 +1211,7 @@
 extern "C" void kernel_launch(void* const* d_in, const int* in_sizes, int n_in, void* d_out, int out_size, void* d_ws, size_t ws_size, hipStream_t stream) {
     static int grid = 0;
     if (grid == 0) {
-        if (n_in != 18 || in_sizes[0] != ML * DM || out_size != ML * DM || ws_size < WS_END) { fprintf(stderr, "kernel_launch: unexpected shapes (n_in %d, in0 %d, out %d, ws %zu < %zu)\n", n_in, n_in > 0 ? in_sizes[0] : -1, out_size, ws_size, (size_t)WS_END); grid = -1; return; }
+        if (n_in != 18 || in_sizes[0] != ML * DM || out_size != ML * DM || ws_size < (size_t)512 * MiB) { fprintf(stderr, "kernel_launch: unexpected shapes (n_in %d, in0 %d, out %d, ws %zu < %zu)\n", n_in, n_in > 0 ? in_sizes[0] : -1, out_size, ws_size, (size_t)WS_END); grid = -1; return; }
         int dev = 0, cus = 0, per_cu = 0;
         if (hipGetDevice(&dev) != hipSuccess || hipDeviceGetAttribute(&cus, hipDeviceAttributeMultiprocessorCount, dev) != hipSuccess) { grid = -1; return; }
         if (hipFuncSetAttribute((const void*)mk_fwd, hipFuncAttributeMaxDynamicSharedMemorySize, LDS_BYTES) != hipSuccess) { fprintf(stderr, "kernel_launch: hipFuncSetAttribute failed\n"); grid = -1; return; }
```

Measured after the change: 3.486 ms. -11.4%, faster.
